# Optimization experiments

Measured on AMD Instinct MI355X. Metric: run time of the kernel, lower is better.

Reference implementation:

```python
"""One inference step (1 layer) of a hybrid decoder: parallel short gated convolution + mLSTM
matrix memory branches merged by per-channel sigmoid gates, then a squared-ReLU MLP, with
DeepNorm post-LayerNorm residuals. One set of weights serves two request groups.

Inputs:
  x_prompt    (BATCH, SEQ, D_MODEL)        new sequences, positions 0..SEQ-1
  x_sample    (DEC_BATCH, DEC_SEQ, D_MODEL) new tokens at positions PAST_LEN..PAST_LEN+DEC_SEQ-1
  state_conv  (DEPTH, DEC_BATCH, CONV_W-1, D_CONV)    last 2 rows of the conv input C*(W_h x)
  state_C     (DEPTH, DEC_BATCH, N_HEADS, D_HEAD, D_HEAD) stabilised mLSTM matrix memory (k x v)
  state_n     (DEPTH, DEC_BATCH, N_HEADS, D_HEAD)     stabilised mLSTM normaliser vector
  state_m     (DEPTH, DEC_BATCH, N_HEADS)             mLSTM running-max stabiliser
  weights with leading DEPTH axis (see setup_inputs).
Output tuple:
  (y_prompt (BATCH,SEQ,D_MODEL), y_sample (DEC_BATCH,DEC_SEQ,D_MODEL),
   conv_prompt (DEPTH,BATCH,CONV_W-1,D_CONV), conv_sample (DEPTH,DEC_BATCH,CONV_W-1,D_CONV),
   C_prompt (DEPTH,BATCH,N_HEADS,D_HEAD,D_HEAD), C_sample (DEPTH,DEC_BATCH,N_HEADS,D_HEAD,D_HEAD),
   n_prompt (DEPTH,BATCH,N_HEADS,D_HEAD), n_sample (DEPTH,DEC_BATCH,N_HEADS,D_HEAD),
   m_prompt (DEPTH,BATCH,N_HEADS), m_sample (DEPTH,DEC_BATCH,N_HEADS))
"""
import jax, jax.numpy as jnp
from jax import lax

D_MODEL = 1024
BATCH = 8
SEQ = 2048
DEPTH = 1
DEC_BATCH = 128
DEC_SEQ = 4

D_CONV = D_MODEL
CONV_W = 3
N_HEADS = 4
D_HEAD = D_MODEL // N_HEADS
D_MLSTM = N_HEADS * D_HEAD
D_FF = 4 * D_MODEL
CHUNK = 128
LN_EPS = 1e-5
ALPHA = (2.0 * DEPTH) ** 0.25
BETA = (8.0 * DEPTH) ** -0.25
F_BIAS_LO = 3.0
F_BIAS_HI = 6.0
D_IN = 3 * D_CONV + 4 * D_MLSTM + 2 * N_HEADS + 2 * D_MODEL


def _split_points():
    sizes = (D_CONV, D_CONV, D_CONV, D_MLSTM, D_MLSTM, D_MLSTM, D_MLSTM,
             N_HEADS, N_HEADS, D_MODEL, D_MODEL)
    pts, acc = [], 0
    for s in sizes[:-1]:
        acc += s
        pts.append(acc)
    return pts


def layer_norm(x, g, b):
    xf = x.astype(jnp.float32)
    mu = jnp.mean(xf, axis=-1, keepdims=True)
    xc = xf - mu
    var = jnp.mean(xc * xc, axis=-1, keepdims=True)
    y = xc * lax.rsqrt(var + LN_EPS) * g.astype(jnp.float32) + b.astype(jnp.float32)
    return y.astype(x.dtype)


def short_conv(u, buf, w):
    """Causal depthwise conv of width CONV_W. u (B,T,Dc), buf (B,CONV_W-1,Dc), w (CONV_W,Dc)."""
    T = u.shape[1]
    up = jnp.concatenate([buf.astype(u.dtype), u], axis=1)
    y = up[:, 0:T] * w[0]
    for j in range(1, CONV_W):
        y = y + up[:, j:j + T] * w[j]
    return y, up[:, -(CONV_W - 1):]


def mlstm_chunkwise(q, k, v, logi, logf, C0, n0, m0, chunk):
    """Exact per-token mLSTM in chunkwise-parallel form with running-max stabiliser.
    q,k,v (B,T,H,D) f32; logi, logf (B,T,H) f32; C0 (B,H,D,D); n0 (B,H,D); m0 (B,H).
    Returns h (B,T,H,D) and final (C, n, m) in stabilised form."""
    Bsz, T, H, D = q.shape
    nc = T // chunk
    L = chunk

    def to_chunks(a):
        return a.reshape(Bsz, nc, L, H, D).transpose(1, 0, 3, 2, 4)

    def g_chunks(a):
        return a.reshape(Bsz, nc, L, H).transpose(1, 0, 3, 2)

    mask = jnp.tril(jnp.ones((L, L), dtype=bool))

    def step(carry, xs):
        C, n, m = carry
        qc, kc, vc, ic, fc = xs
        b = jnp.cumsum(fc, axis=-1)
        inter = b + m[..., None]
        Dm = b[..., :, None] - b[..., None, :] + ic[..., None, :]
        Dm = jnp.where(mask, Dm, -jnp.inf)
        m_t = jnp.maximum(inter, jnp.max(Dm, axis=-1))
        w_inter = jnp.exp(inter - m_t)
        S = jnp.einsum('bhtd,bhsd->bhts', qc, kc) * jnp.exp(Dm - m_t[..., None])
        num = (w_inter[..., None] * jnp.einsum('bhtd,bhdv->bhtv', qc, C)
               + jnp.einsum('bhts,bhsv->bhtv', S, vc))
        den = w_inter * jnp.einsum('bhtd,bhd->bht', qc, n) + jnp.sum(S, axis=-1)
        h = num / jnp.maximum(jnp.abs(den), jnp.exp(-m_t))[..., None]
        m_new = m_t[..., -1]
        decay = jnp.exp(b[..., -1] + m - m_new)
        ws = jnp.exp(ic + b[..., -1:] - b - m_new[..., None])
        C_new = decay[..., None, None] * C + jnp.einsum('bhs,bhsd,bhsv->bhdv', ws, kc, vc)
        n_new = decay[..., None] * n + jnp.einsum('bhs,bhsd->bhd', ws, kc)
        return (C_new, n_new, m_new), h

    (C, n, m), hs = lax.scan(step, (C0, n0, m0),
                             (to_chunks(q), to_chunks(k), to_chunks(v), g_chunks(logi), g_chunks(logf)))
    h = hs.transpose(1, 0, 3, 2, 4).reshape(Bsz, T, H, D)
    return h, C, n, m


def hybrid_layer(x, conv_buf, C0, n0, m0, chunk, w_in, b_gate, conv_w, w_conv_out, mh_g,
                 w_m_out, w_o, ln1_g, ln1_b, w_ff1, w_ff2, ln2_g, ln2_b):
    Bsz, T, _ = x.shape
    f32 = jnp.float32
    z = x @ w_in
    (bg, cg, hc, q, k, v, o, ig, fg, gc, gm) = jnp.split(z, _split_points(), axis=-1)
    conv, new_buf = short_conv(cg * hc, conv_buf, conv_w)
    y_conv = (bg * conv) @ w_conv_out
    qf = q.reshape(Bsz, T, N_HEADS, D_HEAD).astype(f32)
    kf = k.reshape(Bsz, T, N_HEADS, D_HEAD).astype(f32) * (D_HEAD ** -0.5)
    vf = v.reshape(Bsz, T, N_HEADS, D_HEAD).astype(f32)
    bgf = b_gate.astype(f32)
    logi = ig.astype(f32) + bgf[:N_HEADS]
    logf = jax.nn.log_sigmoid(fg.astype(f32) + bgf[N_HEADS:])
    h, C, n, m = mlstm_chunkwise(qf, kf, vf, logi, logf, C0.astype(f32), n0.astype(f32),
                                 m0.astype(f32), chunk)
    mu = jnp.mean(h, axis=-1, keepdims=True)
    hc_ = h - mu
    h = hc_ * lax.rsqrt(jnp.mean(hc_ * hc_, axis=-1, keepdims=True) + LN_EPS)
    h = h.reshape(Bsz, T, D_MLSTM) * mh_g.astype(f32) * jax.nn.sigmoid(o.astype(f32))
    y_m = h.astype(x.dtype) @ w_m_out
    merged = jax.nn.sigmoid(gc) * y_conv + jax.nn.sigmoid(gm) * y_m
    x1 = layer_norm(ALPHA * x + merged @ w_o, ln1_g, ln1_b)
    hid = jnp.square(jax.nn.relu(x1 @ w_ff1))
    x2 = layer_norm(ALPHA * x1 + hid @ w_ff2, ln2_g, ln2_b)
    dt = x.dtype
    return x2, new_buf.astype(dt), C.astype(dt), n.astype(dt), m.astype(dt)


def setup_inputs(seed: int = 0) -> dict:
    key = jax.random.key(seed)
    ks = jax.random.split(key, 24)
    nrm = lambda kk, shape, s: jax.random.normal(kk, shape, jnp.float32) * s
    f_bias = jnp.linspace(F_BIAS_LO, F_BIAS_HI, N_HEADS, dtype=jnp.float32)
    b_gate = jnp.concatenate([
        nrm(ks[9], (DEPTH, N_HEADS), 0.1),
        f_bias[None, :] + nrm(ks[10], (DEPTH, N_HEADS), 0.1)], axis=-1)
    return {
        "x_prompt": nrm(ks[0], (BATCH, SEQ, D_MODEL), 1.0),
        "x_sample": nrm(ks[1], (DEC_BATCH, DEC_SEQ, D_MODEL), 1.0),
        "state_conv": nrm(ks[2], (DEPTH, DEC_BATCH, CONV_W - 1, D_CONV), 1.0),
        "state_C": nrm(ks[3], (DEPTH, DEC_BATCH, N_HEADS, D_HEAD, D_HEAD), 0.1),
        "state_n": nrm(ks[4], (DEPTH, DEC_BATCH, N_HEADS, D_HEAD), 0.1),
        "state_m": 1.0 + nrm(ks[5], (DEPTH, DEC_BATCH, N_HEADS), 0.5),
        "w_in": nrm(ks[6], (DEPTH, D_MODEL, D_IN), D_MODEL ** -0.5),
        "b_gate": b_gate,
        "conv_w": nrm(ks[7], (DEPTH, CONV_W, D_CONV), CONV_W ** -0.5),
        "w_conv_out": nrm(ks[8], (DEPTH, D_CONV, D_MODEL), BETA * D_CONV ** -0.5),
        "mh_g": 1.0 + nrm(ks[11], (DEPTH, D_MLSTM), 0.02),
        "w_m_out": nrm(ks[12], (DEPTH, D_MLSTM, D_MODEL), BETA * D_MLSTM ** -0.5),
        "w_o": nrm(ks[13], (DEPTH, D_MODEL, D_MODEL), BETA * D_MODEL ** -0.5),
        "ln1_g": 1.0 + nrm(ks[14], (DEPTH, D_MODEL), 0.02),
        "ln1_b": nrm(ks[15], (DEPTH, D_MODEL), 0.02),
        "w_ff1": nrm(ks[16], (DEPTH, D_MODEL, D_FF), BETA * D_MODEL ** -0.5),
        "w_ff2": nrm(ks[17], (DEPTH, D_FF, D_MODEL), BETA * D_FF ** -0.5),
        "ln2_g": 1.0 + nrm(ks[18], (DEPTH, D_MODEL), 0.02),
        "ln2_b": nrm(ks[19], (DEPTH, D_MODEL), 0.02),
    }


def reference(x_prompt, x_sample, state_conv, state_C, state_n, state_m, w_in, b_gate, conv_w,
              w_conv_out, mh_g, w_m_out, w_o, ln1_g, ln1_b, w_ff1, w_ff2, ln2_g, ln2_b):
    dt = x_prompt.dtype
    chunk_p = CHUNK if SEQ % CHUNK == 0 else SEQ
    xp, xs = x_prompt, x_sample
    cp_l, cs_l, Cp_l, Cs_l, np_l, ns_l, mp_l, ms_l = [], [], [], [], [], [], [], []
    for l in range(DEPTH):
        params = (w_in[l], b_gate[l], conv_w[l], w_conv_out[l], mh_g[l], w_m_out[l], w_o[l],
                  ln1_g[l], ln1_b[l], w_ff1[l], w_ff2[l], ln2_g[l], ln2_b[l])
        xp, cp, Cp, np_, mp = hybrid_layer(
            xp, jnp.zeros((BATCH, CONV_W - 1, D_CONV), dt),
            jnp.zeros((BATCH, N_HEADS, D_HEAD, D_HEAD), jnp.float32),
            jnp.zeros((BATCH, N_HEADS, D_HEAD), jnp.float32),
            jnp.zeros((BATCH, N_HEADS), jnp.float32), chunk_p, *params)
        xs, cs, Cs, ns, ms = hybrid_layer(
            xs, state_conv[l], state_C[l], state_n[l], state_m[l], DEC_SEQ, *params)
        cp_l.append(cp); cs_l.append(cs); Cp_l.append(Cp); Cs_l.append(Cs)
        np_l.append(np_); ns_l.append(ns); mp_l.append(mp); ms_l.append(ms)
    return (xp, xs, jnp.stack(cp_l), jnp.stack(cs_l), jnp.stack(Cp_l), jnp.stack(Cs_l),
            jnp.stack(np_l), jnp.stack(ns_l), jnp.stack(mp_l), jnp.stack(ms_l))
```

## Files before the change

kernel.hip:

```cpp
#include <hip/hip_runtime.h>
#include <hip/hip_cooperative_groups.h>
#include <cstdio>
namespace cg = cooperative_groups;

#ifndef PHMASK
#define PHMASK 1023
#endif
#ifndef MK_MULTI
#define MK_MULTI 0
#endif

#define LAS __attribute__((address_space(3)))
typedef unsigned short bf16_t;
typedef short bf16x8 __attribute__((ext_vector_type(8)));
typedef float f32x4 __attribute__((ext_vector_type(4)));
typedef float f32x2 __attribute__((ext_vector_type(2)));
typedef unsigned u32x4 __attribute__((ext_vector_type(4)));
typedef unsigned u32x2 __attribute__((ext_vector_type(2)));

constexpr int DM = 1024, NPROMPT = 8 * 2048, NSAMPLE = 128 * 4, NTOK = NPROMPT + NSAMPLE;
constexpr int SEQ = 2048, NH = 4, DH = 256, DFF = 4096, DIN = 9224, NZ = 9216, ZC = 8192;
constexpr float ALPHA = 1.189207115002721f;
constexpr float LN_EPS = 1e-5f;
constexpr int Z_BG = 0, Z_U = 1024, Z_Q = 2048, Z_K = 3072, Z_V = 4096, Z_O = 5120, Z_GC = 6144, Z_GM = 7168;
constexpr size_t O_Y = 0, O_CONVP = 17301504, O_CONVS = 17317888, O_CP = 17580032, O_CS = 19677184, O_NP = 53231616, O_NS = 53239808, O_MP = 53370880, O_MS = 53370912;
constexpr size_t SZ_ACT = (size_t)NTOK * DM * 2;
constexpr size_t WS_XB = 0;
constexpr size_t WS_WIN = WS_XB + SZ_ACT;
constexpr size_t WS_WC = WS_WIN + (size_t)NZ * DM * 2;
constexpr size_t WS_WM = WS_WC + (size_t)DM * DM * 2;
constexpr size_t WS_WO = WS_WM + (size_t)DM * DM * 2;
constexpr size_t WS_W1 = WS_WO + (size_t)DM * DM * 2;
constexpr size_t WS_W2 = WS_W1 + (size_t)DFF * DM * 2;
constexpr size_t WS_G = WS_W2 + (size_t)DFF * DM * 2;
constexpr size_t WS_Z = WS_G + (size_t)NTOK * 8 * 4;
constexpr size_t WS_HID = WS_Z;
constexpr size_t WS_R = WS_Z + (size_t)NTOK * DFF * 2;
constexpr size_t WS_KT = WS_Z + (size_t)NTOK * ZC * 2;
constexpr size_t WS_H = WS_KT + (size_t)32 * 256 * 2048 * 2;
constexpr size_t WS_AC = WS_H + SZ_ACT;
constexpr size_t WS_HN = WS_AC + SZ_ACT;
constexpr size_t WS_BAR = WS_HN + SZ_ACT;
constexpr size_t WS_END = WS_BAR + 16384;
constexpr int LDS_BYTES = 131072 + 16;

struct Params {
    const float *xp, *xs, *sconv, *sC, *sn, *sm, *w_in, *b_gate, *conv_w, *w_co, *mh_g, *w_mo, *w_o, *ln1g, *ln1b, *w_ff1, *w_ff2, *ln2g, *ln2b;
    float* out; unsigned char* ws; int ph_lo, ph_hi;
};

__device__ __forceinline__ unsigned cvt_pk_bf16(float lo, float hi) { unsigned r; asm volatile("v_cvt_pk_bf16_f32 %0, %1, %2" : "=v"(r) : "v"(lo), "v"(hi)); return r; }
__device__ __forceinline__ float bf_lo(unsigned w) { return __uint_as_float(w << 16); }
__device__ __forceinline__ float bf_hi(unsigned w) { return __uint_as_float(w & 0xffff0000u); }
__device__ __forceinline__ float bf2f(bf16_t b) { return __uint_as_float(((unsigned)b) << 16); }
__device__ __forceinline__ float sigmoidf_(float x) { return 1.0f / (1.0f + __expf(-x)); }
__device__ __forceinline__ float wave_sum(float v) {
#pragma unroll
    for (int o = 1; o < 64; o <<= 1) v += __shfl_xor(v, o);
    return v;
}
__device__ __forceinline__ const float* xrow(const Params& p, int r) { return r < NPROMPT ? p.xp + (size_t)r * DM : p.xs + (size_t)(r - NPROMPT) * DM; }
#define LDS_WAIT() asm volatile("s_waitcnt lgkmcnt(0)" ::: "memory")

#define XB_TMO      128
#define XB_XCNT(j)  (256  + 64 * (j))
#define XB_XSUB(j)  (1280 + 64 * (j))
#define XB_XGEN(j)  (2304 + 64 * (j))
#define XB_TOP      3328
#define XB_TOPGEN   3392
#define XCD_BAR_WORDS 3456
#define XB_SPIN_CAP (1u << 22)
__device__ __forceinline__ unsigned xb_ld(unsigned* p)              { return __hip_atomic_load(p, __ATOMIC_RELAXED, __HIP_MEMORY_SCOPE_AGENT); }
__device__ __forceinline__ unsigned xb_add(unsigned* p, unsigned v) { return __hip_atomic_fetch_add(p, v, __ATOMIC_RELAXED, __HIP_MEMORY_SCOPE_AGENT); }
__device__ __forceinline__ unsigned xb_xcc_id() { return (unsigned)__builtin_amdgcn_s_getreg((3 << 11) | 20) & 0xFu; }
#define XB_SPIN(cond, bar) do { unsigned _sp = 0; while (cond) { __builtin_amdgcn_s_sleep(1); \
    if ((++_sp & 255u) == 0u) { if (xb_ld(&(bar)[XB_TMO])) break; if (_sp > XB_SPIN_CAP) { atomicAdd(&(bar)[XB_TMO], 1u); break; } } } } while (0)
struct XcdBarrier { unsigned* bar; unsigned x; volatile LAS unsigned* st; };
__device__ __forceinline__ XcdBarrier xcd_barrier_post(unsigned* bar, volatile LAS unsigned* st) {
    XcdBarrier b; b.bar = bar; b.x = xb_xcc_id(); b.st = st;
    if (threadIdx.x == 0) (void)xb_add(&bar[XB_XCNT(b.x)], 1u);
    return b;
}
__device__ __forceinline__ void xcd_barrier_complete(unsigned* bar, unsigned x, unsigned& nloc, unsigned& nx) {
    const unsigned G = gridDim.x * gridDim.y * gridDim.z;
    unsigned sum, cnt, mine, sp = 0u;
    for (;;) {
        sum = 0u; cnt = 0u; mine = 0u;
#pragma unroll
        for (unsigned j = 0; j < 16; ++j) { const unsigned c = xb_ld(&bar[XB_XCNT(j)]); sum += c; cnt += (c > 0u) ? 1u : 0u; mine = (j == x) ? c : mine; }
        if (sum == G) break;
        __builtin_amdgcn_s_sleep(1);
        if ((++sp & 255u) == 0u) { if (xb_ld(&bar[XB_TMO])) break; if (sp > XB_SPIN_CAP) { atomicAdd(&bar[XB_TMO], 1u); break; } }
    }
    nloc = mine > 0u ? mine : 1u; nx = cnt > 0u ? cnt : 1u;
}
__device__ __forceinline__ void xcd_barrier(const XcdBarrier& b) {
    asm volatile("s_waitcnt vmcnt(0)" ::: "memory");
    __syncthreads();
    if (threadIdx.x == 0) {
        unsigned* bar = b.bar;
        __builtin_amdgcn_s_waitcnt(0);
        unsigned nloc = b.st[0], nx = b.st[1];
        if (nloc == 0u) { xcd_barrier_complete(bar, b.x, nloc, nx); b.st[0] = nloc; b.st[1] = nx; }
        const unsigned old = xb_add(&bar[XB_XSUB(b.x)], 1u);
        const unsigned gen = old / nloc;
        if (old + 1u == (gen + 1u) * nloc) {
            __builtin_amdgcn_fence(__ATOMIC_RELEASE, "agent");
            asm volatile("s_waitcnt vmcnt(0)" ::: "memory");
            const unsigned og = xb_add(&bar[XB_TOP], 1u);
            const unsigned tg = og / nx;
            if (og + 1u == (tg + 1u) * nx) xb_add(&bar[XB_TOPGEN], 1u);
            else XB_SPIN(xb_ld(&bar[XB_TOPGEN]) == tg, bar);
            __builtin_amdgcn_fence(__ATOMIC_ACQUIRE, "agent");
            xb_add(&bar[XB_XGEN(b.x)], 1u);
            asm volatile("s_waitcnt vmcnt(0)" ::: "memory");
        } else {
            XB_SPIN(xb_ld(&bar[XB_XGEN(b.x)]) == gen, bar);
            __builtin_amdgcn_fence(__ATOMIC_ACQUIRE, "agent");
            asm volatile("s_waitcnt vmcnt(0)" ::: "memory");
        }
    }
    __syncthreads();
}

namespace pg8 {
constexpr int BM = 256, BK = 64, HALF = 128, HTB = HALF * BK * 2, NXCD = 8, WGM = 8;
__host__ __device__ __forceinline__ int lds_byte(int r, int c) { const int st = (r >> 4) * 2 + (c >> 5), rr = r & 15, cc = c & 31, ob = rr * 64 + cc * 2; return st * 1024 + (ob ^ (((ob >> 9) & 1) << 5)); }
__host__ __device__ __forceinline__ void stage_rc(int b, int& R, int& C) { const int st = b / 1024, sb = b % 1024, swz = sb ^ (((sb >> 9) & 1) << 5); R = (st >> 1) * 16 + swz / 64; C = (st & 1) * 32 + (swz % 64) / 2; }
__host__ __device__ __forceinline__ int perm32(int rho) { const int n = rho >> 4, i = rho & 15; return 8 * (i >> 2) + 4 * n + (i & 3); }
struct Unit { int pm, pn; };
struct Gemm { const bf16_t* A; const bf16_t* Bt; int M, N, K; };
struct StaticOrder {
    int nM, nN, nwg, G, c;
    __device__ void init(int M, int N, int G_, int c_) { nM = M / BM; nN = N / BM; nwg = nM * nN; G = G_; c = c_; }
    __device__ bool next(int i, Unit& u) const {
        const long L = (long)i * G + c; if (L >= nwg) return false;
        int wgid = (int)L; { const int q = nwg / NXCD, r = nwg % NXCD, xcd = wgid % NXCD, off = wgid / NXCD; wgid = (xcd < r ? xcd * (q + 1) : r * (q + 1) + (xcd - r) * q) + off; }
        const int nig = WGM * nN, gid = wgid / nig, fm = gid * WGM, gsz = (nM - fm) < WGM ? (nM - fm) : WGM;
        u.pm = fm + ((wgid % nig) % gsz); u.pn = (wgid % nig) / gsz; return true;
    }
};

template <class Epi>
__device__ __forceinline__ void gemm_phase(LAS unsigned char* lds, const Gemm g, const StaticOrder& S, const Epi& E) {
    const int tid = threadIdx.x, wid = __builtin_amdgcn_readfirstlane(tid >> 6), lane = tid & 63, wr = wid >> 2, wc = wid & 3, fr = lane & 15, fq = lane >> 4;
    const int K = g.K, nt = K / BK;
    unsigned voffA[2], voffB[2];
#pragma unroll
    for (int i = 0; i < 2; ++i) { int R, C; stage_rc(tid * 16 + i * 8192, R, C); const int Rb = (R & ~31) + perm32(R & 31);
        voffA[i] = (unsigned)(R * K + C) * 2u; voffB[i] = (unsigned)(Rb * K + C) * 2u; }
    const size_t kstep = (size_t)(BK * 2);
    const size_t hstep = (size_t)HALF * K * 2;
    const size_t tstep = 2 * hstep;
    const unsigned ldsw = (unsigned)wid * 1024u;
    const int aoff = lds_byte(wr * 64 + fr, fq * 8), boff = lds_byte(wc * 32 + fr, fq * 8);
#define PG8_SA(b, h) (((b) * 2 + (h)) * HTB)
#define PG8_SB(b, h) ((4 + (b) * 2 + (h)) * HTB)
#define PG8_STAGE(bufoff, gbase, voff) do { _Pragma("unroll") for (int _i = 0; _i < 2; ++_i) \
        __builtin_amdgcn_global_load_lds((const unsigned*)((const char*)(gbase) + (voff)[_i]), (LAS unsigned*)(lds + (bufoff) + ldsw + _i * 8192), 16, 0, 0); } while (0)
#define PG8_LDA(dst, b, h) do { _Pragma("unroll") for (int m = 0; m < 4; ++m) _Pragma("unroll") for (int k = 0; k < 2; ++k) dst[m][k] = *(const LAS bf16x8*)(lds + PG8_SA(b, h) + aoff + m * 2048 + k * 1024); } while (0)
#define PG8_LDB(dst, b, h) do { _Pragma("unroll") for (int n = 0; n < 2; ++n) _Pragma("unroll") for (int k = 0; k < 2; ++k) dst[n][k] = *(const LAS bf16x8*)(lds + PG8_SB(b, h) + boff + n * 2048 + k * 1024); } while (0)
#define PG8_MMA(ai, bj, At, Bt) do { __builtin_amdgcn_s_setprio(1); _Pragma("unroll") for (int m = 0; m < 4; ++m) _Pragma("unroll") for (int n = 0; n < 2; ++n) _Pragma("unroll") for (int k = 0; k < 2; ++k) \
        acc[ai][bj][m][n] = __builtin_amdgcn_mfma_f32_16x16x32_bf16(Bt[n][k], At[m][k], acc[ai][bj][m][n], 0, 0, 0); __builtin_amdgcn_s_setprio(0); } while (0)
#define PG8_WAIT_V(n) asm volatile("s_waitcnt vmcnt(" #n ")" ::: "memory")
#define PG8_WAIT_L(n) asm volatile("s_waitcnt lgkmcnt(" #n ")" ::: "memory")
#define PG8_BAR __builtin_amdgcn_s_barrier()
#define PG8_SCHED __builtin_amdgcn_sched_barrier(0)
    Unit cur, nxt; int ui = 0;
    if (!S.next(0, cur)) return;
    f32x4 acc[2][2][4][2];
#pragma unroll
    for (int a = 0; a < 2; ++a)
#pragma unroll
        for (int b = 0; b < 2; ++b)
#pragma unroll
            for (int m = 0; m < 4; ++m)
#pragma unroll
                for (int n = 0; n < 2; ++n) acc[a][b][m][n] = (f32x4){0.f, 0.f, 0.f, 0.f};
    bf16x8 At[4][2], B0[2][2], B1[2][2];
    const char* cA = (const char*)g.A + (size_t)cur.pm * tstep; const char* cB = (const char*)g.Bt + (size_t)cur.pn * tstep;
    PG8_STAGE(PG8_SB(0, 0), cB, voffB); PG8_STAGE(PG8_SA(0, 0), cA, voffA); PG8_STAGE(PG8_SB(0, 1), cB + hstep, voffB); PG8_STAGE(PG8_SA(0, 1), cA + hstep, voffA);
    if (wr == 1) PG8_BAR;
    PG8_WAIT_V(4); PG8_BAR;
    PG8_STAGE(PG8_SB(1, 0), cB + kstep, voffB); PG8_STAGE(PG8_SA(1, 0), cA + kstep, voffA); PG8_STAGE(PG8_SB(1, 1), cB + hstep + kstep, voffB);
    PG8_WAIT_V(6); PG8_BAR;
    for (;;) {
        const bool has_next = S.next(ui + 1, nxt);
        const char* nA = has_next ? (const char*)g.A + (size_t)nxt.pm * tstep : cA; const char* nB = has_next ? (const char*)g.Bt + (size_t)nxt.pn * tstep : cB;
        for (int t = 0; t < nt; t += 2) {
            const bool last = (t == nt - 2);
            const char* a1 = cA + (size_t)(t + 1) * kstep;
            const char* a2 = last ? nA : cA + (size_t)(t + 2) * kstep; const char* b2 = last ? nB : cB + (size_t)(t + 2) * kstep;
            const char* a3 = a2 + kstep; const char* b3 = b2 + kstep;
            PG8_LDB(B0, 0, 0); PG8_SCHED; PG8_LDA(At, 0, 0); PG8_STAGE(PG8_SA(1, 1), a1 + hstep, voffA);
            PG8_WAIT_L(8); PG8_BAR; PG8_WAIT_L(0); PG8_MMA(0, 0, At, B0); PG8_BAR; PG8_SCHED;
            PG8_LDB(B1, 0, 1); PG8_STAGE(PG8_SB(0, 0), b2, voffB);
            PG8_BAR; PG8_WAIT_L(0); PG8_MMA(0, 1, At, B1); PG8_BAR;
            PG8_LDA(At, 0, 1); PG8_STAGE(PG8_SA(0, 0), a2, voffA);
            PG8_BAR; PG8_WAIT_L(0); PG8_MMA(1, 0, At, B0); PG8_BAR; PG8_SCHED;
            PG8_STAGE(PG8_SB(0, 1), b2 + hstep, voffB);
            PG8_WAIT_V(6); PG8_BAR; PG8_MMA(1, 1, At, B1); PG8_BAR;
            PG8_LDB(B0, 1, 0); PG8_SCHED; PG8_LDA(At, 1, 0); PG8_STAGE(PG8_SA(0, 1), a2 + hstep, voffA);
            PG8_WAIT_L(8); PG8_BAR; PG8_WAIT_L(0); PG8_MMA(0, 0, At, B0); PG8_BAR; PG8_SCHED;
            PG8_LDB(B1, 1, 1); PG8_STAGE(PG8_SB(1, 0), b3, voffB);
            PG8_BAR; PG8_WAIT_L(0); PG8_MMA(0, 1, At, B1); PG8_BAR;
            PG8_LDA(At, 1, 1); PG8_STAGE(PG8_SA(1, 0), a3, voffA);
            PG8_BAR; PG8_WAIT_L(0); PG8_MMA(1, 0, At, B0); PG8_BAR; PG8_SCHED;
            PG8_STAGE(PG8_SB(1, 1), b3 + hstep, voffB);
            PG8_WAIT_V(6); PG8_BAR; PG8_MMA(1, 1, At, B1); PG8_BAR;
        }
        E(acc, cur, wr, wc, fr, fq);
        if (!has_next) break;
#pragma unroll
        for (int a = 0; a < 2; ++a)
#pragma unroll
            for (int b = 0; b < 2; ++b)
#pragma unroll
                for (int m = 0; m < 4; ++m)
#pragma unroll
                    for (int n = 0; n < 2; ++n) acc[a][b][m][n] = (f32x4){0.f, 0.f, 0.f, 0.f};
        cur = nxt; cA = nA; cB = nB; ++ui;
    }
    PG8_WAIT_V(0);
    if (wr == 0) PG8_BAR;
    PG8_BAR;
#undef PG8_SA
#undef PG8_SB
#undef PG8_STAGE
#undef PG8_LDA
#undef PG8_LDB
#undef PG8_MMA
#undef PG8_WAIT_V
#undef PG8_WAIT_L
#undef PG8_BAR
#undef PG8_SCHED
}
}
using pg8::Unit;

#define EPI_LOOP_BEGIN \
    _Pragma("unroll") for (int ai = 0; ai < 2; ++ai) _Pragma("unroll") for (int m = 0; m < 4; ++m) { const int row = u.pm * 256 + ai * 128 + wr * 64 + m * 16 + fr; \
    _Pragma("unroll") for (int bj = 0; bj < 2; ++bj) { const int lc = bj * 128 + wc * 32 + 8 * fq; const f32x4 v0 = acc[ai][bj][m][0], v1 = acc[ai][bj][m][1];
#define EPI_LOOP_END } }

struct EpiZ {
    bf16_t* Z; bf16_t* KT;
    __device__ __forceinline__ void operator()(const f32x4 (&acc)[2][2][4][2], const Unit& u, int wr, int wc, int fr, int fq) const {
        const int pn = u.pn;
        if (pn >= 4 && pn < 12) {
#pragma unroll
            for (int ai = 0; ai < 2; ++ai)
#pragma unroll
                for (int m = 0; m < 4; ++m) { const int row = u.pm * 256 + ai * 128 + wr * 64 + m * 16 + fr;
                    const f32x4 a0 = acc[ai][0][m][0] * acc[ai][1][m][0], a1 = acc[ai][0][m][1] * acc[ai][1][m][1];
                    u32x4 w; w.x = cvt_pk_bf16(a0[0], a0[1]); w.y = cvt_pk_bf16(a0[2], a0[3]); w.z = cvt_pk_bf16(a1[0], a1[1]); w.w = cvt_pk_bf16(a1[2], a1[3]);
                    *(u32x4*)(Z + (size_t)row * ZC + Z_U + (pn - 4) * 128 + wc * 32 + 8 * fq) = w; }
            return;
        }
        const int zc0 = pn < 4 ? pn * 256 : Z_Q + (pn - 12) * 256;
        const int grp = pn < 4 ? -1 : (pn - 12) >> 2;
        EPI_LOOP_BEGIN
            f32x4 a0 = v0, a1 = v1;
            if (grp >= 3) {
#pragma unroll
                for (int j = 0; j < 4; ++j) { a0[j] = sigmoidf_(a0[j]); a1[j] = sigmoidf_(a1[j]); }
            }
            u32x4 w; w.x = cvt_pk_bf16(a0[0], a0[1]); w.y = cvt_pk_bf16(a0[2], a0[3]); w.z = cvt_pk_bf16(a1[0], a1[1]); w.w = cvt_pk_bf16(a1[2], a1[3]);
            *(u32x4*)(Z + (size_t)row * ZC + zc0 + lc) = w;
            if (grp == 1 && row < NPROMPT) {
                const int b = row >> 11, t = row & 2047, hd = (pn - 16) * 256 + lc;
                bf16_t* kt = KT + ((size_t)(b * 1024 + hd)) * SEQ + t;
                kt[0 * SEQ] = (bf16_t)(w.x & 0xffff); kt[1 * SEQ] = (bf16_t)(w.x >> 16); kt[2 * SEQ] = (bf16_t)(w.y & 0xffff); kt[3 * SEQ] = (bf16_t)(w.y >> 16);
                kt[4 * SEQ] = (bf16_t)(w.z & 0xffff); kt[5 * SEQ] = (bf16_t)(w.z >> 16); kt[6 * SEQ] = (bf16_t)(w.w & 0xffff); kt[7 * SEQ] = (bf16_t)(w.w >> 16);
            }
        EPI_LOOP_END
    }
};
struct EpiGate {
    bf16_t* O; const bf16_t* T; const bf16_t* Z; int gcol; int add;
    __device__ __forceinline__ void operator()(const f32x4 (&acc)[2][2][4][2], const Unit& u, int wr, int wc, int fr, int fq) const {
        EPI_LOOP_BEGIN
            const int col = u.pn * 256 + lc;
            const u32x4 gw = *(const u32x4*)(Z + (size_t)row * ZC + gcol + col);
            f32x4 a0, a1;
            a0[0] = bf_lo(gw.x) * v0[0]; a0[1] = bf_hi(gw.x) * v0[1]; a0[2] = bf_lo(gw.y) * v0[2]; a0[3] = bf_hi(gw.y) * v0[3];
            a1[0] = bf_lo(gw.z) * v1[0]; a1[1] = bf_hi(gw.z) * v1[1]; a1[2] = bf_lo(gw.w) * v1[2]; a1[3] = bf_hi(gw.w) * v1[3];
            if (add) { const u32x4 tw = *(const u32x4*)(T + (size_t)row * DM + col);
                a0[0] += bf_lo(tw.x); a0[1] += bf_hi(tw.x); a0[2] += bf_lo(tw.y); a0[3] += bf_hi(tw.y); a1[0] += bf_lo(tw.z); a1[1] += bf_hi(tw.z); a1[2] += bf_lo(tw.w); a1[3] += bf_hi(tw.w); }
            u32x4 w; w.x = cvt_pk_bf16(a0[0], a0[1]); w.y = cvt_pk_bf16(a0[2], a0[3]); w.z = cvt_pk_bf16(a1[0], a1[1]); w.w = cvt_pk_bf16(a1[2], a1[3]);
            *(u32x4*)(O + (size_t)row * DM + col) = w;
        EPI_LOOP_END
    }
};
struct EpiResX {
    float* R; const float* xp; const float* xs;
    __device__ __forceinline__ void operator()(const f32x4 (&acc)[2][2][4][2], const Unit& u, int wr, int wc, int fr, int fq) const {
        EPI_LOOP_BEGIN
            const int col = u.pn * 256 + lc;
            const float* xr = (row < NPROMPT ? xp + (size_t)row * DM : xs + (size_t)(row - NPROMPT) * DM) + col;
            const f32x4 x0 = *(const f32x4*)xr, x1 = *(const f32x4*)(xr + 4);
            *(f32x4*)(R + (size_t)row * DM + col) = x0 * ALPHA + v0; *(f32x4*)(R + (size_t)row * DM + col + 4) = x1 * ALPHA + v1;
        EPI_LOOP_END
    }
};
struct EpiResB {
    float* R; const bf16_t* X1;
    __device__ __forceinline__ void operator()(const f32x4 (&acc)[2][2][4][2], const Unit& u, int wr, int wc, int fr, int fq) const {
        EPI_LOOP_BEGIN
            const int col = u.pn * 256 + lc;
            const u32x4 xw = *(const u32x4*)(X1 + (size_t)row * DM + col);
            f32x4 a0, a1;
            a0[0] = bf_lo(xw.x) * ALPHA + v0[0]; a0[1] = bf_hi(xw.x) * ALPHA + v0[1]; a0[2] = bf_lo(xw.y) * ALPHA + v0[2]; a0[3] = bf_hi(xw.y) * ALPHA + v0[3];
            a1[0] = bf_lo(xw.z) * ALPHA + v1[0]; a1[1] = bf_hi(xw.z) * ALPHA + v1[1]; a1[2] = bf_lo(xw.w) * ALPHA + v1[2]; a1[3] = bf_hi(xw.w) * ALPHA + v1[3];
            *(f32x4*)(R + (size_t)row * DM + col) = a0; *(f32x4*)(R + (size_t)row * DM + col + 4) = a1;
        EPI_LOOP_END
    }
};
struct EpiHid {
    bf16_t* Hd;
    __device__ __forceinline__ void operator()(const f32x4 (&acc)[2][2][4][2], const Unit& u, int wr, int wc, int fr, int fq) const {
        EPI_LOOP_BEGIN
            const int col = u.pn * 256 + lc;
            f32x4 a0, a1;
#pragma unroll
            for (int j = 0; j < 4; ++j) { const float r0 = fmaxf(v0[j], 0.f), r1 = fmaxf(v1[j], 0.f); a0[j] = r0 * r0; a1[j] = r1 * r1; }
            u32x4 w; w.x = cvt_pk_bf16(a0[0], a0[1]); w.y = cvt_pk_bf16(a0[2], a0[3]); w.z = cvt_pk_bf16(a1[0], a1[1]); w.w = cvt_pk_bf16(a1[2], a1[3]);
            *(u32x4*)(Hd + (size_t)row * DFF + col) = w;
        EPI_LOOP_END
    }
};

__device__ __forceinline__ void transpose_item(const float* W, int ldw, int K, int src0, bf16_t* WT, int dst0, int kb, float scale, LAS float* scr, int lane) {
    const int k0 = kb * 64;
#pragma unroll 8
    for (int i = 0; i < 32; ++i) { const int kk = 2 * i + (lane >> 5); scr[kk * 33 + (lane & 31)] = W[(size_t)(k0 + kk) * ldw + src0 + (lane & 31)]; }
    LDS_WAIT();
    const int c = lane & 7;
#pragma unroll
    for (int j = 0; j < 4; ++j) { const int n = (lane >> 3) + 8 * j; const LAS float* s = scr + (8 * c) * 33 + n;
        u32x4 o; o.x = cvt_pk_bf16(s[0 * 33] * scale, s[1 * 33] * scale); o.y = cvt_pk_bf16(s[2 * 33] * scale, s[3 * 33] * scale);
        o.z = cvt_pk_bf16(s[4 * 33] * scale, s[5 * 33] * scale); o.w = cvt_pk_bf16(s[6 * 33] * scale, s[7 * 33] * scale);
        *(u32x4*)(WT + (size_t)(dst0 + n) * K + k0 + 8 * c) = o; }
    LDS_WAIT();
}
__device__ __forceinline__ void phase0(const Params& p, LAS unsigned char* lds) {
    const int tid = threadIdx.x, wid = tid >> 6, lane = tid & 63;
    const int gw = blockIdx.x * 8 + wid, NGW = gridDim.x * 8;
    LAS float* scr = (LAS float*)(lds + wid * 8704);
    LAS float* wg = (LAS float*)(lds + 73728);
    for (int e = tid; e < 2048; e += 512) { const int k = e >> 1, hf = e & 1; *(LAS f32x4*)(wg + k * 8 + hf * 4) = *(const f32x4*)(p.w_in + (size_t)k * DIN + 7168 + hf * 4); }
    __syncthreads();
    bf16_t* WIN = (bf16_t*)(p.ws + WS_WIN);
    constexpr int I_IN = 72 * 4 * 16, I_SQ = 32 * 16, I_F1 = 128 * 16, I_F2 = 32 * 64;
    constexpr int NITEMS = I_IN + 3 * I_SQ + I_F1 + I_F2;
    for (int it = gw; it < NITEMS; it += NGW) {
        int r = it;
        if (r < I_IN) { const int kb = r & 15, nb = r >> 4, g = nb >> 2, sub = nb & 3;
            int src; if (g < 8) src = g * 128; else if (g < 24) { const int pr = (g - 8) >> 1, hf = (g - 8) & 1; src = (hf ? 2048 : 1024) + pr * 128; } else if (g < 56) src = 3072 + (g - 24) * 128; else src = 7176 + (g - 56) * 128;
            const float sc = (g >= 32 && g < 40) ? 0.0625f : 1.0f;
            transpose_item(p.w_in, DIN, DM, src + sub * 32, WIN, g * 128 + sub * 32, kb, sc, scr, lane); continue; }
        r -= I_IN;
        if (r < 3 * I_SQ) { const int w = r / I_SQ, q = r % I_SQ, kb = q & 15, nb = q >> 4;
            const float* W = w == 0 ? p.w_co : (w == 1 ? p.w_mo : p.w_o); bf16_t* WT = (bf16_t*)(p.ws + (w == 0 ? WS_WC : (w == 1 ? WS_WM : WS_WO)));
            transpose_item(W, DM, DM, nb * 32, WT, nb * 32, kb, 1.0f, scr, lane); continue; }
        r -= 3 * I_SQ;
        if (r < I_F1) { const int kb = r & 15, nb = r >> 4; transpose_item(p.w_ff1, DFF, DM, nb * 32, (bf16_t*)(p.ws + WS_W1), nb * 32, kb, 1.0f, scr, lane); continue; }
        r -= I_F1;
        { const int kb = r & 63, nb = r >> 6; transpose_item(p.w_ff2, DM, DFF, nb * 32, (bf16_t*)(p.ws + WS_W2), nb * 32, kb, 1.0f, scr, lane); }
    }
    bf16_t* XB = (bf16_t*)(p.ws + WS_XB); float* G = (float*)(p.ws + WS_G);
    for (int r = gw; r < NTOK; r += NGW) {
        const float* xr = xrow(p, r);
        float g8[8];
#pragma unroll
        for (int j = 0; j < 8; ++j) g8[j] = 0.f;
#pragma unroll
        for (int j = 0; j < 4; ++j) { const int k = j * 256 + lane * 4; const f32x4 v = *(const f32x4*)(xr + k);
            u32x2 w; w.x = cvt_pk_bf16(v[0], v[1]); w.y = cvt_pk_bf16(v[2], v[3]); *(u32x2*)(XB + (size_t)r * DM + k) = w;
#pragma unroll
            for (int e = 0; e < 4; ++e) { const f32x4 wa = *(const LAS f32x4*)(wg + (k + e) * 8), wb = *(const LAS f32x4*)(wg + (k + e) * 8 + 4);
#pragma unroll
                for (int q = 0; q < 4; ++q) { g8[q] += v[e] * wa[q]; g8[4 + q] += v[e] * wb[q]; } } }
#pragma unroll
        for (int j = 0; j < 8; ++j) g8[j] = wave_sum(g8[j]);
        if (lane < 4) { G[(size_t)r * 8 + lane] = g8[0] * (lane == 0) + g8[1] * (lane == 1) + g8[2] * (lane == 2) + g8[3] * (lane == 3) + p.b_gate[lane]; }
        else if (lane < 8) { const float f = g8[4] * (lane == 4) + g8[5] * (lane == 5) + g8[6] * (lane == 6) + g8[7] * (lane == 7) + p.b_gate[lane];
            G[(size_t)r * 8 + lane] = fminf(f, 0.f) - log1pf(__expf(-fabsf(f))); }
    }
    __syncthreads();
}

constexpr int KS_LD = 264, VT_LD = 136;
constexpr int L_KSH = 0, L_CT = 128 * KS_LD * 2, L_VT = L_CT + 48 * KS_LD * 2, L_VW = L_VT + 48 * VT_LD * 2, L_SC = L_VW + 48 * VT_LD * 2;
__device__ __forceinline__ void mlstm_prompt_item(const Params& p, LAS unsigned char* lds, int bh, int vs) {
    const int tid = threadIdx.x, wid = __builtin_amdgcn_readfirstlane(tid >> 6), lane = tid & 63, li = lane & 15, kg = lane >> 4;
    const int b = bh >> 2, h = bh & 3, j0 = vs * 32;
    LAS bf16_t* Ksh = (LAS bf16_t*)(lds + L_KSH); LAS bf16_t* CTsh = (LAS bf16_t*)(lds + L_CT); LAS bf16_t* VTsh = (LAS bf16_t*)(lds + L_VT); LAS bf16_t* VWsh = (LAS bf16_t*)(lds + L_VW);
    LAS float* sA = (LAS float*)(lds + L_SC); LAS float* sG = sA + 128; LAS float* sB = sG + 128;
    const bf16_t* Z = (const bf16_t*)(p.ws + WS_Z); const bf16_t* KT = (const bf16_t*)(p.ws + WS_KT); const float* G = (const float*)(p.ws + WS_G); bf16_t* H = (bf16_t*)(p.ws + WS_H);
    for (int e = tid; e < 48 * KS_LD / 2; e += 512) ((LAS unsigned*)CTsh)[e] = 0u;
    for (int e = tid; e < 16 * VT_LD; e += 512) { const int rr = e / VT_LD; VTsh[32 * VT_LD + e] = rr == 0 ? (bf16_t)0x3F80 : (bf16_t)0; VWsh[32 * VT_LD + e] = 0; }
    f32x4 Cacc[2][3];
#pragma unroll
    for (int db = 0; db < 2; ++db)
#pragma unroll
        for (int jb = 0; jb < 3; ++jb) Cacc[db][jb] = (f32x4){0.f, 0.f, 0.f, 0.f};
    float m_prev = 0.f;
    for (int c = 0; c < 16; ++c) {
        const int tok0 = b * SEQ + c * 128;
        u32x4 kp[8];
#pragma unroll
        for (int i = 0; i < 8; ++i) { const int pc = i * 512 + tid, row = pc >> 5, c8 = pc & 31; kp[i] = *(const u32x4*)(Z + (size_t)(tok0 + row) * ZC + Z_K + h * 256 + c8 * 8); }
        const int vs_s = tid >> 2, vs_q = tid & 3;
        const u32x4 vp = *(const u32x4*)(Z + (size_t)(tok0 + vs_s) * ZC + Z_V + h * 256 + j0 + vs_q * 8);
        bf16x8 qf[8];
#pragma unroll
        for (int kk = 0; kk < 8; ++kk) qf[kk] = *(const bf16x8*)(Z + (size_t)(tok0 + 16 * wid + li) * ZC + Z_Q + h * 256 + kk * 32 + kg * 8);
        bf16x8 ktf[2][4];
#pragma unroll
        for (int db = 0; db < 2; ++db)
#pragma unroll
            for (int k2 = 0; k2 < 4; ++k2) ktf[db][k2] = *(const bf16x8*)(KT + ((size_t)(bh * 256 + (2 * wid + db) * 16 + li)) * SEQ + c * 128 + k2 * 32 + kg * 8);
        if (wid == 0) {
            const float i0 = G[(size_t)(tok0 + lane) * 8 + h], f0 = G[(size_t)(tok0 + lane) * 8 + 4 + h];
            const float i1 = G[(size_t)(tok0 + 64 + lane) * 8 + h], f1 = G[(size_t)(tok0 + 64 + lane) * 8 + 4 + h];
            float b0 = f0, b1 = f1;
#pragma unroll
            for (int o = 1; o < 64; o <<= 1) { const float t0 = __shfl_up(b0, o), t1 = __shfl_up(b1, o); if (lane >= o) { b0 += t0; b1 += t1; } }
            b1 += __shfl(b0, 63);
            const float a0 = i0 - b0, a1 = i1 - b1;
            float p0 = a0, p1 = a1;
#pragma unroll
            for (int o = 1; o < 64; o <<= 1) { const float t0 = __shfl_up(p0, o), t1 = __shfl_up(p1, o); if (lane >= o) { p0 = fmaxf(p0, t0); p1 = fmaxf(p1, t1); } }
            p1 = fmaxf(p1, __shfl(p0, 63));
            sA[lane] = a0; sA[64 + lane] = a1; sG[lane] = fmaxf(m_prev, p0); sG[64 + lane] = fmaxf(m_prev, p1); sB[lane] = b0; sB[64 + lane] = b1;
        }
        __syncthreads();
        const float g_last = sG[127], b_last = sB[127];
#pragma unroll
        for (int i = 0; i < 8; ++i) { const int pc = i * 512 + tid, row = pc >> 5, c8 = pc & 31; *(LAS u32x4*)(Ksh + row * KS_LD + c8 * 8) = kp[i]; }
        {
            const float wsv = __expf(sA[vs_s] - g_last);
            const unsigned vw[4] = {vp.x, vp.y, vp.z, vp.w};
#pragma unroll
            for (int e = 0; e < 4; ++e) { const int j = vs_q * 8 + 2 * e; const float lo = bf_lo(vw[e]), hi = bf_hi(vw[e]);
                VTsh[j * VT_LD + vs_s] = (bf16_t)(vw[e] & 0xffff); VTsh[(j + 1) * VT_LD + vs_s] = (bf16_t)(vw[e] >> 16);
                const unsigned sw = cvt_pk_bf16(lo * wsv, hi * wsv);
                VWsh[j * VT_LD + vs_s] = (bf16_t)(sw & 0xffff); VWsh[(j + 1) * VT_LD + vs_s] = (bf16_t)(sw >> 16); }
            if (vs_q == 0) VWsh[32 * VT_LD + vs_s] = (bf16_t)(cvt_pk_bf16(wsv, 0.f) & 0xffff);
        }
        __syncthreads();
        {
            const int t_loc = 16 * wid + li;
            const float g_t = sG[t_loc], b_t = sB[t_loc];
            f32x4 ST[8];
#pragma unroll
            for (int sb = 0; sb < 8; ++sb) { ST[sb] = (f32x4){0.f, 0.f, 0.f, 0.f};
                if (sb <= wid) {
#pragma unroll
                    for (int kk = 0; kk < 8; ++kk) { const bf16x8 kf = *(const LAS bf16x8*)(Ksh + (sb * 16 + li) * KS_LD + kk * 32 + kg * 8);
                        ST[sb] = __builtin_amdgcn_mfma_f32_16x16x32_bf16(kf, qf[kk], ST[sb], 0, 0, 0); }
                    const f32x4 av = *(const LAS f32x4*)(sA + sb * 16 + kg * 4);
#pragma unroll
                    for (int r = 0; r < 4; ++r) { const float wgt = __expf(av[r] - g_t); const bool ok = (sb < wid) || (kg * 4 + r <= li); ST[sb][r] = ok ? ST[sb][r] * wgt : 0.f; }
                } }
            f32x4 nt[3], it[3];
#pragma unroll
            for (int jb = 0; jb < 3; ++jb) { nt[jb] = (f32x4){0.f, 0.f, 0.f, 0.f}; it[jb] = (f32x4){0.f, 0.f, 0.f, 0.f}; }
#pragma unroll
            for (int k2 = 0; k2 < 4; ++k2) if (2 * k2 <= wid) {
                u32x4 pw; pw.x = cvt_pk_bf16(ST[2 * k2][0], ST[2 * k2][1]); pw.y = cvt_pk_bf16(ST[2 * k2][2], ST[2 * k2][3]);
                pw.z = cvt_pk_bf16(ST[2 * k2 + 1][0], ST[2 * k2 + 1][1]); pw.w = cvt_pk_bf16(ST[2 * k2 + 1][2], ST[2 * k2 + 1][3]);
                bf16x8 pf; __builtin_memcpy(&pf, &pw, 16);
#pragma unroll
                for (int jb = 0; jb < 3; ++jb) { const LAS bf16_t* vr = VTsh + (jb * 16 + li) * VT_LD + k2 * 32 + kg * 4;
                    u32x4 vw4; const u32x2 lo = *(const LAS u32x2*)vr, hi = *(const LAS u32x2*)(vr + 16); vw4.x = lo.x; vw4.y = lo.y; vw4.z = hi.x; vw4.w = hi.y;
                    bf16x8 vf; __builtin_memcpy(&vf, &vw4, 16);
                    nt[jb] = __builtin_amdgcn_mfma_f32_16x16x32_bf16(vf, pf, nt[jb], 0, 0, 0); } }
#pragma unroll
            for (int kk = 0; kk < 8; ++kk)
#pragma unroll
                for (int jb = 0; jb < 3; ++jb) { const bf16x8 cf = *(const LAS bf16x8*)(CTsh + (jb * 16 + li) * KS_LD + kk * 32 + kg * 8);
                    it[jb] = __builtin_amdgcn_mfma_f32_16x16x32_bf16(cf, qf[kk], it[jb], 0, 0, 0); }
            const float w_int = __expf(m_prev - g_t);
#pragma unroll
            for (int jb = 0; jb < 3; ++jb) nt[jb] = nt[jb] + it[jb] * w_int;
            const float den = __shfl(nt[2][0], li);
            const float rden = 1.0f / fmaxf(fabsf(den), __expf(-(b_t + g_t)));
#pragma unroll
            for (int jb = 0; jb < 2; ++jb) { u32x2 w; w.x = cvt_pk_bf16(nt[jb][0] * rden, nt[jb][1] * rden); w.y = cvt_pk_bf16(nt[jb][2] * rden, nt[jb][3] * rden);
                *(u32x2*)(H + (size_t)(tok0 + t_loc) * DM + h * 256 + j0 + jb * 16 + kg * 4) = w; }
        }
        __syncthreads();
        {
            const float decay = __expf(m_prev - g_last);
#pragma unroll
            for (int db = 0; db < 2; ++db)
#pragma unroll
                for (int jb = 0; jb < 3; ++jb) Cacc[db][jb] = Cacc[db][jb] * decay;
#pragma unroll
            for (int k2 = 0; k2 < 4; ++k2)
#pragma unroll
                for (int jb = 0; jb < 3; ++jb) { const bf16x8 vf = *(const LAS bf16x8*)(VWsh + (jb * 16 + li) * VT_LD + k2 * 32 + kg * 8);
#pragma unroll
                    for (int db = 0; db < 2; ++db) Cacc[db][jb] = __builtin_amdgcn_mfma_f32_16x16x32_bf16(ktf[db][k2], vf, Cacc[db][jb], 0, 0, 0); }
#pragma unroll
            for (int db = 0; db < 2; ++db)
#pragma unroll
                for (int jb = 0; jb < 3; ++jb) { u32x2 w; w.x = cvt_pk_bf16(Cacc[db][jb][0], Cacc[db][jb][1]); w.y = cvt_pk_bf16(Cacc[db][jb][2], Cacc[db][jb][3]);
                    *(LAS u32x2*)(CTsh + (jb * 16 + li) * KS_LD + (2 * wid + db) * 16 + kg * 4) = w; }
            m_prev = b_last + g_last;
        }
    }
#pragma unroll
    for (int db = 0; db < 2; ++db) { const int d0 = (2 * wid + db) * 16 + kg * 4;
#pragma unroll
        for (int jb = 0; jb < 2; ++jb)
#pragma unroll
            for (int r = 0; r < 4; ++r) p.out[O_CP + ((size_t)(bh * 256 + d0 + r)) * 256 + j0 + jb * 16 + li] = Cacc[db][jb][r];
        if (vs == 0 && li == 0) {
#pragma unroll
            for (int r = 0; r < 4; ++r) p.out[O_NP + (size_t)bh * 256 + d0 + r] = Cacc[db][2][r]; } }
    if (vs == 0 && tid == 0) p.out[O_MP + bh] = m_prev;
    __syncthreads();
}

__device__ __forceinline__ void mlstm_sample_item(const Params& p, LAS unsigned char* lds, int item) {
    const int tid = threadIdx.x, bs = item >> 2, h = item & 3, tok0 = NPROMPT + bs * 4;
    LAS float* sq = (LAS float*)lds; LAS float* sk = sq + 1024; LAS float* sv = sk + 1024; LAS float* sn0 = sv + 1024; LAS float* sdot = sn0 + 256; LAS float* sc = sdot + 32; LAS float* sred = sc + 64;
    const bf16_t* Z = (const bf16_t*)(p.ws + WS_Z); const float* G = (const float*)(p.ws + WS_G); bf16_t* H = (bf16_t*)(p.ws + WS_H);
    for (int e = tid; e < 3072; e += 512) { const int which = e >> 10, idx = e & 1023, t = idx >> 8, d = idx & 255;
        sq[e] = bf2f(Z[(size_t)(tok0 + t) * ZC + Z_Q + which * 1024 + h * 256 + d]); }
    if (tid < 256) sn0[tid] = p.sn[(size_t)item * 256 + tid];
    __syncthreads();
    {
        const int id = tid >> 4, part = tid & 15;
        if (id < 20) { const LAS float* va = id < 16 ? sq + (id >> 2) * 256 : sq + (id - 16) * 256; const LAS float* vb = id < 16 ? sk + (id & 3) * 256 : sn0;
            float s = 0.f;
#pragma unroll
            for (int e = 0; e < 16; ++e) s += va[part * 16 + e] * vb[part * 16 + e];
            s += __shfl_xor(s, 8); s += __shfl_xor(s, 4); s += __shfl_xor(s, 2); s += __shfl_xor(s, 1);
            if (part == 0) sdot[id] = s; }
    }
    __syncthreads();
    if (tid == 0) {
        const float m0 = p.sm[item];
        float li_[4], lf_[4], bb[4], aa[4], gg[4];
#pragma unroll
        for (int s = 0; s < 4; ++s) { li_[s] = G[(size_t)(tok0 + s) * 8 + h]; lf_[s] = G[(size_t)(tok0 + s) * 8 + 4 + h]; }
        float cum = 0.f, pm = m0;
#pragma unroll
        for (int s = 0; s < 4; ++s) { cum += lf_[s]; bb[s] = cum; aa[s] = li_[s] - cum; pm = fmaxf(pm, aa[s]); gg[s] = pm; }
#pragma unroll
        for (int t = 0; t < 4; ++t) { const float wi = __expf(m0 - gg[t]); float den = wi * sdot[16 + t];
#pragma unroll
            for (int s = 0; s < 4; ++s) { const float S = s <= t ? sdot[t * 4 + s] * __expf(aa[s] - gg[t]) : 0.f; sc[16 + t * 4 + s] = S; den += S; }
            sc[t] = wi; sc[12 + t] = 1.0f / fmaxf(fabsf(den), __expf(-(bb[t] + gg[t]))); }
#pragma unroll
        for (int s = 0; s < 4; ++s) sc[4 + s] = __expf(aa[s] - gg[3]);
        sc[8] = __expf(m0 - gg[3]); sc[9] = bb[3] + gg[3];
    }
    __syncthreads();
    const float decay = sc[8]; const float ws0 = sc[4], ws1 = sc[5], ws2 = sc[6], ws3 = sc[7];
    const int c4 = tid & 63, rw = tid >> 6, col = c4 * 4;
    const f32x4 v0 = *(const LAS f32x4*)(sv + col), v1 = *(const LAS f32x4*)(sv + 256 + col), v2 = *(const LAS f32x4*)(sv + 512 + col), v3 = *(const LAS f32x4*)(sv + 768 + col);
    f32x4 a0 = {0.f, 0.f, 0.f, 0.f}, a1 = a0, a2 = a0, a3 = a0;
    const float* C0 = p.sC + (size_t)item * 65536; float* C1 = p.out + O_CS + (size_t)item * 65536;
#pragma unroll 8
    for (int r = 0; r < 32; ++r) { const int d = rw * 32 + r;
        const f32x4 cv = *(const f32x4*)(C0 + (size_t)d * 256 + col);
        a0 += cv * sq[d]; a1 += cv * sq[256 + d]; a2 += cv * sq[512 + d]; a3 += cv * sq[768 + d];
        const f32x4 cn = cv * decay + v0 * (ws0 * sk[d]) + v1 * (ws1 * sk[256 + d]) + v2 * (ws2 * sk[512 + d]) + v3 * (ws3 * sk[768 + d]);
        *(f32x4*)(C1 + (size_t)d * 256 + col) = cn; }
    *(LAS f32x4*)(sred + (rw * 4 + 0) * 256 + col) = a0; *(LAS f32x4*)(sred + (rw * 4 + 1) * 256 + col) = a1; *(LAS f32x4*)(sred + (rw * 4 + 2) * 256 + col) = a2; *(LAS f32x4*)(sred + (rw * 4 + 3) * 256 + col) = a3;
    __syncthreads();
#pragma unroll
    for (int e = 0; e < 2; ++e) { const int o = tid + 512 * e, t = o >> 8, cx = o & 255;
        float inter = 0.f;
#pragma unroll
        for (int w = 0; w < 8; ++w) inter += sred[(w * 4 + t) * 256 + cx];
        float num = sc[t] * inter;
#pragma unroll
        for (int s = 0; s < 4; ++s) num += sc[16 + t * 4 + s] * sv[s * 256 + cx];
        H[(size_t)(tok0 + t) * DM + h * 256 + cx] = (bf16_t)(cvt_pk_bf16(num * sc[12 + t], 0.f) & 0xffff); }
    if (tid < 256) p.out[O_NS + (size_t)item * 256 + tid] = decay * sn0[tid] + ws0 * sk[tid] + ws1 * sk[256 + tid] + ws2 * sk[512 + tid] + ws3 * sk[768 + tid];
    if (tid == 0) p.out[O_MS + item] = sc[9];
    __syncthreads();
}

__device__ __forceinline__ void conv_items(const Params& p) {
    const bf16_t* Z = (const bf16_t*)(p.ws + WS_Z); bf16_t* AC = (bf16_t*)(p.ws + WS_AC);
    const int gt = blockIdx.x * 512 + threadIdx.x, NG = gridDim.x * 512;
    for (int unit = gt; unit < NTOK * 128; unit += NG) {
        const int r = unit >> 7, ch = (unit & 127) * 8;
        const u32x4 uw = *(const u32x4*)(Z + (size_t)r * ZC + Z_U + ch), bw = *(const u32x4*)(Z + (size_t)r * ZC + Z_BG + ch);
        float u0[8], u1[8], u2[8], bg[8];
        const unsigned uu[4] = {uw.x, uw.y, uw.z, uw.w}, bb[4] = {bw.x, bw.y, bw.z, bw.w};
#pragma unroll
        for (int e = 0; e < 4; ++e) { u2[2 * e] = bf_lo(uu[e]); u2[2 * e + 1] = bf_hi(uu[e]); bg[2 * e] = bf_lo(bb[e]); bg[2 * e + 1] = bf_hi(bb[e]); }
        const bool prompt = r < NPROMPT; const int t = prompt ? (r & 2047) : ((r - NPROMPT) & 3); const int bs = (r - NPROMPT) >> 2;
        if (t >= 1) { const u32x4 w = *(const u32x4*)(Z + (size_t)(r - 1) * ZC + Z_U + ch); const unsigned q[4] = {w.x, w.y, w.z, w.w};
#pragma unroll
            for (int e = 0; e < 4; ++e) { u1[2 * e] = bf_lo(q[e]); u1[2 * e + 1] = bf_hi(q[e]); } }
        else if (prompt) {
#pragma unroll
            for (int e = 0; e < 8; ++e) u1[e] = 0.f; }
        else { const float* sp = p.sconv + ((size_t)bs * 2 + 1) * DM + ch;
#pragma unroll
            for (int e = 0; e < 8; ++e) u1[e] = sp[e]; }
        if (t >= 2) { const u32x4 w = *(const u32x4*)(Z + (size_t)(r - 2) * ZC + Z_U + ch); const unsigned q[4] = {w.x, w.y, w.z, w.w};
#pragma unroll
            for (int e = 0; e < 4; ++e) { u0[2 * e] = bf_lo(q[e]); u0[2 * e + 1] = bf_hi(q[e]); } }
        else if (prompt) {
#pragma unroll
            for (int e = 0; e < 8; ++e) u0[e] = 0.f; }
        else { const float* sp = p.sconv + ((size_t)bs * 2 + t) * DM + ch;
#pragma unroll
            for (int e = 0; e < 8; ++e) u0[e] = sp[e]; }
        float o[8];
#pragma unroll
        for (int e = 0; e < 8; ++e) o[e] = bg[e] * (p.conv_w[ch + e] * u0[e] + p.conv_w[DM + ch + e] * u1[e] + p.conv_w[2 * DM + ch + e] * u2[e]);
        u32x4 w; w.x = cvt_pk_bf16(o[0], o[1]); w.y = cvt_pk_bf16(o[2], o[3]); w.z = cvt_pk_bf16(o[4], o[5]); w.w = cvt_pk_bf16(o[6], o[7]);
        *(u32x4*)(AC + (size_t)r * DM + ch) = w;
        float* so = nullptr;
        if (prompt) { if (t >= SEQ - 2) so = p.out + O_CONVP + ((size_t)(r >> 11) * 2 + (t - (SEQ - 2))) * DM + ch; }
        else if (t >= 2) so = p.out + O_CONVS + ((size_t)bs * 2 + (t - 2)) * DM + ch;
        if (so) {
#pragma unroll
            for (int e = 0; e < 8; ++e) so[e] = u2[e]; }
    }
}

__device__ __forceinline__ void hn_items(const Params& p) {
    const bf16_t* Z = (const bf16_t*)(p.ws + WS_Z); const bf16_t* H = (const bf16_t*)(p.ws + WS_H); bf16_t* HN = (bf16_t*)(p.ws + WS_HN);
    const int lane = threadIdx.x & 63, gw = blockIdx.x * 8 + (threadIdx.x >> 6), NGW = gridDim.x * 8, c0 = lane * 16;
    f32x4 mg[4];
#pragma unroll
    for (int j = 0; j < 4; ++j) mg[j] = *(const f32x4*)(p.mh_g + c0 + 4 * j);
    for (int r = gw; r < NTOK; r += NGW) {
        const u32x4 h0 = *(const u32x4*)(H + (size_t)r * DM + c0), h1 = *(const u32x4*)(H + (size_t)r * DM + c0 + 8);
        const u32x4 o0 = *(const u32x4*)(Z + (size_t)r * ZC + Z_O + c0), o1 = *(const u32x4*)(Z + (size_t)r * ZC + Z_O + c0 + 8);
        const unsigned hw[8] = {h0.x, h0.y, h0.z, h0.w, h1.x, h1.y, h1.z, h1.w}, ow[8] = {o0.x, o0.y, o0.z, o0.w, o1.x, o1.y, o1.z, o1.w};
        float v[16]; float s = 0.f;
#pragma unroll
        for (int e = 0; e < 8; ++e) { v[2 * e] = bf_lo(hw[e]); v[2 * e + 1] = bf_hi(hw[e]); s += v[2 * e] + v[2 * e + 1]; }
        s += __shfl_xor(s, 1); s += __shfl_xor(s, 2); s += __shfl_xor(s, 4); s += __shfl_xor(s, 8);
        const float mean = s * (1.0f / 256.0f); float q = 0.f;
#pragma unroll
        for (int e = 0; e < 16; ++e) { v[e] -= mean; q += v[e] * v[e]; }
        q += __shfl_xor(q, 1); q += __shfl_xor(q, 2); q += __shfl_xor(q, 4); q += __shfl_xor(q, 8);
        const float rstd = 1.0f / sqrtf(q * (1.0f / 256.0f) + LN_EPS);
        unsigned ww[8];
#pragma unroll
        for (int e = 0; e < 8; ++e) { const float g0 = mg[(2 * e) >> 2][(2 * e) & 3], g1 = mg[(2 * e + 1) >> 2][(2 * e + 1) & 3];
            ww[e] = cvt_pk_bf16(v[2 * e] * rstd * g0 * bf_lo(ow[e]), v[2 * e + 1] * rstd * g1 * bf_hi(ow[e])); }
        u32x4 w0, w1; w0.x = ww[0]; w0.y = ww[1]; w0.z = ww[2]; w0.w = ww[3]; w1.x = ww[4]; w1.y = ww[5]; w1.z = ww[6]; w1.w = ww[7];
        *(u32x4*)(HN + (size_t)r * DM + c0) = w0; *(u32x4*)(HN + (size_t)r * DM + c0 + 8) = w1;
    }
}

template <bool OUT_F32>
__device__ __forceinline__ void ln_rows(const float* R, const float* gam, const float* bet, void* out) {
    const int lane = threadIdx.x & 63, gw = blockIdx.x * 8 + (threadIdx.x >> 6), NGW = gridDim.x * 8;
    f32x4 gv[4], bv[4];
#pragma unroll
    for (int j = 0; j < 4; ++j) { gv[j] = *(const f32x4*)(gam + j * 256 + lane * 4); bv[j] = *(const f32x4*)(bet + j * 256 + lane * 4); }
    for (int r = gw; r < NTOK; r += NGW) {
        f32x4 v[4]; float s = 0.f;
#pragma unroll
        for (int j = 0; j < 4; ++j) { v[j] = *(const f32x4*)(R + (size_t)r * DM + j * 256 + lane * 4); s += (v[j][0] + v[j][1]) + (v[j][2] + v[j][3]); }
        const float mean = wave_sum(s) * (1.0f / DM); float q = 0.f;
#pragma unroll
        for (int j = 0; j < 4; ++j) { v[j] = v[j] - mean; q += (v[j][0] * v[j][0] + v[j][1] * v[j][1]) + (v[j][2] * v[j][2] + v[j][3] * v[j][3]); }
        const float rstd = 1.0f / sqrtf(wave_sum(q) * (1.0f / DM) + LN_EPS);
#pragma unroll
        for (int j = 0; j < 4; ++j) { const f32x4 y = v[j] * rstd * gv[j] + bv[j];
            if (OUT_F32) *(f32x4*)((float*)out + (size_t)r * DM + j * 256 + lane * 4) = y;
            else { u32x2 w; w.x = cvt_pk_bf16(y[0], y[1]); w.y = cvt_pk_bf16(y[2], y[3]); *(u32x2*)((bf16_t*)out + (size_t)r * DM + j * 256 + lane * 4) = w; } }
    }
}

__global__ void __launch_bounds__(512, 2) mega(Params p) {
    extern __shared__ __attribute__((aligned(16))) unsigned char shm_raw[];
    LAS unsigned char* lds = (LAS unsigned char*)shm_raw;
    const int G = gridDim.x, c = blockIdx.x;
    unsigned char* ws = p.ws;
    volatile LAS unsigned* xst = (volatile LAS unsigned*)(lds + 131072);
    if (threadIdx.x == 0) { xst[0] = 0u; xst[1] = 0u; }
    __syncthreads();
    const XcdBarrier xb = xcd_barrier_post((unsigned*)(ws + WS_BAR), xst);
    if (p.ph_hi > 64) cg::this_grid().sync();
#if MK_MULTI
#define PH_SYNC(k)
#else
#define PH_SYNC(k) do { if (p.ph_lo <= (k) && (k) + 1 < p.ph_hi) xcd_barrier(xb); } while (0)
#endif
#define PH_ON(k) (((PHMASK >> (k)) & 1) && p.ph_lo <= (k) && (k) < p.ph_hi)
#ifndef REPMASK
#define REPMASK 0
#endif
    if (PH_ON(0)) phase0(p, lds);
    PH_SYNC(0);
    if (PH_ON(1)) { pg8::StaticOrder S; S.init(NTOK, NZ, G, c); pg8::Gemm g{(const bf16_t*)(ws + WS_XB), (const bf16_t*)(ws + WS_WIN), NTOK, NZ, DM};
        EpiZ E{(bf16_t*)(ws + WS_Z), (bf16_t*)(ws + WS_KT)}; pg8::gemm_phase(lds, g, S, E); }
    PH_SYNC(1);
    if (PH_ON(2)) {
        for (int it = c; it < 256; it += G) { const int xcd = it & 7, idx = it >> 3; mlstm_prompt_item(p, lds, xcd * 4 + (idx >> 3), idx & 7); }
        for (int it = c; it < 512; it += G) mlstm_sample_item(p, lds, it);
        conv_items(p);
    }
    PH_SYNC(2);
    if (PH_ON(3)) { hn_items(p);
        pg8::StaticOrder S; S.init(NTOK, DM, G, c); pg8::Gemm g{(const bf16_t*)(ws + WS_AC), (const bf16_t*)(ws + WS_WC), NTOK, DM, DM};
        EpiGate E{(bf16_t*)(ws + WS_XB), nullptr, (const bf16_t*)(ws + WS_Z), Z_GC, 0}; pg8::gemm_phase(lds, g, S, E); }
    PH_SYNC(3);
    if (PH_ON(4)) { pg8::StaticOrder S; S.init(NTOK, DM, G, c); pg8::Gemm g{(const bf16_t*)(ws + WS_HN), (const bf16_t*)(ws + WS_WM), NTOK, DM, DM};
        EpiGate E{(bf16_t*)(ws + WS_AC), (const bf16_t*)(ws + WS_XB), (const bf16_t*)(ws + WS_Z), Z_GM, 1}; pg8::gemm_phase(lds, g, S, E); }
    PH_SYNC(4);
    if (PH_ON(5)) { pg8::StaticOrder S; S.init(NTOK, DM, G, c); pg8::Gemm g{(const bf16_t*)(ws + WS_AC), (const bf16_t*)(ws + WS_WO), NTOK, DM, DM};
        EpiResX E{(float*)(ws + WS_R), p.xp, p.xs}; pg8::gemm_phase(lds, g, S, E); }
    PH_SYNC(5);
    if (PH_ON(6)) ln_rows<false>((const float*)(ws + WS_R), p.ln1g, p.ln1b, ws + WS_H);
    PH_SYNC(6);
    if (PH_ON(7)) { pg8::StaticOrder S; S.init(NTOK, DFF, G, c); pg8::Gemm g{(const bf16_t*)(ws + WS_H), (const bf16_t*)(ws + WS_W1), NTOK, DFF, DM};
        EpiHid E{(bf16_t*)(ws + WS_HID)}; pg8::gemm_phase(lds, g, S, E); }
    PH_SYNC(7);
    if (PH_ON(8)) { pg8::StaticOrder S; S.init(NTOK, DM, G, c); pg8::Gemm g{(const bf16_t*)(ws + WS_HID), (const bf16_t*)(ws + WS_W2), NTOK, DM, DFF};
        EpiResB E{(float*)(ws + WS_R), (const bf16_t*)(ws + WS_H)}; pg8::gemm_phase(lds, g, S, E); }
    PH_SYNC(8);
    if (PH_ON(9)) ln_rows<true>((const float*)(ws + WS_R), p.ln2g, p.ln2b, p.out + O_Y);
}

extern "C" void kernel_launch(void* const* d_in, const int* in_sizes, int n_in, void* d_out, int out_size, void* d_ws, size_t ws_size, hipStream_t stream) {
    static int grid = 0;
    if (grid == 0) {
        if (n_in != 19 || ws_size < WS_END) { fprintf(stderr, "kernel_launch: unexpected inputs (n_in %d, ws %zu, need %zu)\n", n_in, ws_size, (size_t)WS_END); grid = -1; return; }
        int dev = 0, cus = 0, per_cu = 0;
        hipGetDevice(&dev); hipDeviceGetAttribute(&cus, hipDeviceAttributeMultiprocessorCount, dev);
        hipFuncSetAttribute((const void*)mega, hipFuncAttributeMaxDynamicSharedMemorySize, LDS_BYTES);
        hipOccupancyMaxActiveBlocksPerMultiprocessor(&per_cu, (const void*)mega, 512, LDS_BYTES);
        if (per_cu < 1 || cus < 1) { fprintf(stderr, "kernel_launch: occupancy query says %d blocks/CU on %d CUs\n", per_cu, cus); grid = -1; return; }
        grid = cus;
    }
    if (grid < 0) return;
    Params p{};
    const float** f = (const float**)&p;
    for (int i = 0; i < 19; ++i) f[i] = (const float*)d_in[i];
    p.out = (float*)d_out; p.ws = (unsigned char*)d_ws;
#if MK_MULTI
    for (int ph = 0; ph < 10; ++ph) for (int rep = 0; rep < ((REPMASK >> ph) & 1) + 1; ++rep) { p.ph_lo = ph; p.ph_hi = ph + 1; hipLaunchKernelGGL(mega, dim3(grid), dim3(512), LDS_BYTES, stream, p); }
#else
    p.ph_lo = 0; p.ph_hi = 10;
    if (hipMemsetAsync((char*)d_ws + WS_BAR, 0, 16384, stream) != hipSuccess) { fprintf(stderr, "memset failed\n"); return; }
    void* args[] = {&p};
    hipError_t e = hipLaunchCooperativeKernel((const void*)mega, dim3(grid), dim3(512), args, LDS_BYTES, stream);
    if (e != hipSuccess) fprintf(stderr, "cooperative launch failed: %s (grid %d)\n", hipGetErrorString(e), grid);
#endif
}
```

Before: 1.361 ms.

## Store q/k/v head-major, prefetch next chunk in mLSTM, batch conv and C-state loads

The input-projection epilogue now writes q, k and v into separate head-major buffers, so each (batch, head) slice is contiguous, and the Z buffer shrinks from 8192 to 5120 columns. The prompt mLSTM loop issues the next chunk's k, v, q and gate loads early so they overlap the current chunk's compute. The sample mLSTM streams C-state rows with nontemporal, double-buffered loads and stores. The conv pass holds the conv weights in registers and batches four rows of loads per iteration. The aim is to cut strided global traffic and hide memory latency, at the cost of extra workspace and more register pressure.

Result: faster. 1.287 ms (-5.4%).

```diff
diff --git a/kernel.hip b/kernel.hip
--- a/kernel.hip
+++ b/kernel.hip
@@ -19,10 +19,11 @@
 typedef unsigned u32x2 __attribute__((ext_vector_type(2)));
 
 constexpr int DM = 1024, NPROMPT = 8 * 2048, NSAMPLE = 128 * 4, NTOK = NPROMPT + NSAMPLE;
-constexpr int SEQ = 2048, NH = 4, DH = 256, DFF = 4096, DIN = 9224, NZ = 9216, ZC = 8192;
+constexpr int SEQ = 2048, NH = 4, DH = 256, DFF = 4096, DIN = 9224, NZ = 9216, ZC = 5120;
 constexpr float ALPHA = 1.189207115002721f;
 constexpr float LN_EPS = 1e-5f;
-constexpr int Z_BG = 0, Z_U = 1024, Z_Q = 2048, Z_K = 3072, Z_V = 4096, Z_O = 5120, Z_GC = 6144, Z_GM = 7168;
+constexpr int Z_BG = 0, Z_U = 1024, Z_O = 2048, Z_GC = 3072, Z_GM = 4096;
+constexpr int HM_SAMPLE0 = 32 * 2048;
 constexpr size_t O_Y = 0, O_CONVP = 17301504, O_CONVS = 17317888, O_CP = 17580032, O_CS = 19677184, O_NP = 53231616, O_NS = 53239808, O_MP = 53370880, O_MS = 53370912;
 constexpr size_t SZ_ACT = (size_t)NTOK * DM * 2;
 constexpr size_t WS_XB = 0;
@@ -36,7 +37,8 @@
 constexpr size_t WS_Z = WS_G + (size_t)NTOK * 8 * 4;
 constexpr size_t WS_HID = WS_Z;
 constexpr size_t WS_R = WS_Z + (size_t)NTOK * DFF * 2;
-constexpr size_t WS_KT = WS_Z + (size_t)NTOK * ZC * 2;
+constexpr size_t WS_QKV = WS_Z + (size_t)NTOK * ZC * 2;
+constexpr size_t WS_KT = WS_QKV + 3 * SZ_ACT;
 constexpr size_t WS_H = WS_KT + (size_t)32 * 256 * 2048 * 2;
 constexpr size_t WS_AC = WS_H + SZ_ACT;
 constexpr size_t WS_HN = WS_AC + SZ_ACT;
@@ -244,7 +246,7 @@
 #define EPI_LOOP_END } }
 
 struct EpiZ {
-    bf16_t* Z; bf16_t* KT;
+    bf16_t* Z; bf16_t* QKV; bf16_t* KT;
     __device__ __forceinline__ void operator()(const f32x4 (&acc)[2][2][4][2], const Unit& u, int wr, int wc, int fr, int fq) const {
         const int pn = u.pn;
         if (pn >= 4 && pn < 12) {
@@ -257,22 +259,31 @@
                     *(u32x4*)(Z + (size_t)row * ZC + Z_U + (pn - 4) * 128 + wc * 32 + 8 * fq) = w; }
             return;
         }
-        const int zc0 = pn < 4 ? pn * 256 : Z_Q + (pn - 12) * 256;
-        const int grp = pn < 4 ? -1 : (pn - 12) >> 2;
+        if (pn >= 12 && pn < 24) {
+            const int grp = (pn - 12) >> 2, hh = (pn - 12) & 3;
+            bf16_t* dst = QKV + (size_t)grp * NTOK * DM;
+            EPI_LOOP_BEGIN
+                const size_t rr = row < NPROMPT ? (size_t)((row >> 11) * 4 + hh) * SEQ + (row & 2047) : (size_t)HM_SAMPLE0 + (size_t)(((row - NPROMPT) >> 2) * 4 + hh) * 4 + ((row - NPROMPT) & 3);
+                u32x4 w; w.x = cvt_pk_bf16(v0[0], v0[1]); w.y = cvt_pk_bf16(v0[2], v0[3]); w.z = cvt_pk_bf16(v1[0], v1[1]); w.w = cvt_pk_bf16(v1[2], v1[3]);
+                *(u32x4*)(dst + rr * 256 + lc) = w;
+                if (grp == 1 && row < NPROMPT) {
+                    bf16_t* kt = KT + ((size_t)(((row >> 11) * 4 + hh) * 256 + lc)) * SEQ + (row & 2047);
+                    kt[0 * SEQ] = (bf16_t)(w.x & 0xffff); kt[1 * SEQ] = (bf16_t)(w.x >> 16); kt[2 * SEQ] = (bf16_t)(w.y & 0xffff); kt[3 * SEQ] = (bf16_t)(w.y >> 16);
+                    kt[4 * SEQ] = (bf16_t)(w.z & 0xffff); kt[5 * SEQ] = (bf16_t)(w.z >> 16); kt[6 * SEQ] = (bf16_t)(w.w & 0xffff); kt[7 * SEQ] = (bf16_t)(w.w >> 16);
+                }
+            EPI_LOOP_END
+            return;
+        }
+        const int zc0 = pn < 4 ? pn * 256 : Z_O + (pn - 24) * 256;
+        const bool sg = pn >= 24;
         EPI_LOOP_BEGIN
             f32x4 a0 = v0, a1 = v1;
-            if (grp >= 3) {
+            if (sg) {
 #pragma unroll
                 for (int j = 0; j < 4; ++j) { a0[j] = sigmoidf_(a0[j]); a1[j] = sigmoidf_(a1[j]); }
             }
             u32x4 w; w.x = cvt_pk_bf16(a0[0], a0[1]); w.y = cvt_pk_bf16(a0[2], a0[3]); w.z = cvt_pk_bf16(a1[0], a1[1]); w.w = cvt_pk_bf16(a1[2], a1[3]);
             *(u32x4*)(Z + (size_t)row * ZC + zc0 + lc) = w;
-            if (grp == 1 && row < NPROMPT) {
-                const int b = row >> 11, t = row & 2047, hd = (pn - 16) * 256 + lc;
-                bf16_t* kt = KT + ((size_t)(b * 1024 + hd)) * SEQ + t;
-                kt[0 * SEQ] = (bf16_t)(w.x & 0xffff); kt[1 * SEQ] = (bf16_t)(w.x >> 16); kt[2 * SEQ] = (bf16_t)(w.y & 0xffff); kt[3 * SEQ] = (bf16_t)(w.y >> 16);
-                kt[4 * SEQ] = (bf16_t)(w.z & 0xffff); kt[5 * SEQ] = (bf16_t)(w.z >> 16); kt[6 * SEQ] = (bf16_t)(w.w & 0xffff); kt[7 * SEQ] = (bf16_t)(w.w >> 16);
-            }
         EPI_LOOP_END
     }
 };
@@ -397,7 +408,8 @@
     const int b = bh >> 2, h = bh & 3, j0 = vs * 32;
     LAS bf16_t* Ksh = (LAS bf16_t*)(lds + L_KSH); LAS bf16_t* CTsh = (LAS bf16_t*)(lds + L_CT); LAS bf16_t* VTsh = (LAS bf16_t*)(lds + L_VT); LAS bf16_t* VWsh = (LAS bf16_t*)(lds + L_VW);
     LAS float* sA = (LAS float*)(lds + L_SC); LAS float* sG = sA + 128; LAS float* sB = sG + 128;
-    const bf16_t* Z = (const bf16_t*)(p.ws + WS_Z); const bf16_t* KT = (const bf16_t*)(p.ws + WS_KT); const float* G = (const float*)(p.ws + WS_G); bf16_t* H = (bf16_t*)(p.ws + WS_H);
+    const bf16_t* QH = (const bf16_t*)(p.ws + WS_QKV) + (size_t)bh * SEQ * 256; const bf16_t* KH = QH + (size_t)NTOK * DM; const bf16_t* VH = KH + (size_t)NTOK * DM;
+    const bf16_t* KT = (const bf16_t*)(p.ws + WS_KT) + (size_t)bh * 256 * SEQ; const float* G = (const float*)(p.ws + WS_G) + (size_t)b * SEQ * 8; bf16_t* H = (bf16_t*)(p.ws + WS_H);
     for (int e = tid; e < 48 * KS_LD / 2; e += 512) ((LAS unsigned*)CTsh)[e] = 0u;
     for (int e = tid; e < 16 * VT_LD; e += 512) { const int rr = e / VT_LD; VTsh[32 * VT_LD + e] = rr == 0 ? (bf16_t)0x3F80 : (bf16_t)0; VWsh[32 * VT_LD + e] = 0; }
     f32x4 Cacc[2][3];
@@ -406,34 +418,28 @@
 #pragma unroll
         for (int jb = 0; jb < 3; ++jb) Cacc[db][jb] = (f32x4){0.f, 0.f, 0.f, 0.f};
     float m_prev = 0.f;
+    const int vs_s = tid >> 2, vs_q = tid & 3;
+    u32x4 kp[8]; u32x4 vp; bf16x8 qf[8]; float gi0 = 0.f, gf0 = 0.f, gi1 = 0.f, gf1 = 0.f;
+#pragma unroll
+    for (int i = 0; i < 8; ++i) kp[i] = *(const u32x4*)(KH + (size_t)(i * 512 + tid) * 8);
+    vp = *(const u32x4*)(VH + (size_t)vs_s * 256 + j0 + vs_q * 8);
+#pragma unroll
+    for (int kk = 0; kk < 8; ++kk) qf[kk] = *(const bf16x8*)(QH + (size_t)(16 * wid + li) * 256 + kk * 32 + kg * 8);
+    if (wid == 0) { gi0 = G[(size_t)lane * 8 + h]; gf0 = G[(size_t)lane * 8 + 4 + h]; gi1 = G[(size_t)(64 + lane) * 8 + h]; gf1 = G[(size_t)(64 + lane) * 8 + 4 + h]; }
     for (int c = 0; c < 16; ++c) {
-        const int tok0 = b * SEQ + c * 128;
-        u32x4 kp[8];
-#pragma unroll
-        for (int i = 0; i < 8; ++i) { const int pc = i * 512 + tid, row = pc >> 5, c8 = pc & 31; kp[i] = *(const u32x4*)(Z + (size_t)(tok0 + row) * ZC + Z_K + h * 256 + c8 * 8); }
-        const int vs_s = tid >> 2, vs_q = tid & 3;
-        const u32x4 vp = *(const u32x4*)(Z + (size_t)(tok0 + vs_s) * ZC + Z_V + h * 256 + j0 + vs_q * 8);
-        bf16x8 qf[8];
-#pragma unroll
-        for (int kk = 0; kk < 8; ++kk) qf[kk] = *(const bf16x8*)(Z + (size_t)(tok0 + 16 * wid + li) * ZC + Z_Q + h * 256 + kk * 32 + kg * 8);
-        bf16x8 ktf[2][4];
-#pragma unroll
-        for (int db = 0; db < 2; ++db)
-#pragma unroll
-            for (int k2 = 0; k2 < 4; ++k2) ktf[db][k2] = *(const bf16x8*)(KT + ((size_t)(bh * 256 + (2 * wid + db) * 16 + li)) * SEQ + c * 128 + k2 * 32 + kg * 8);
+        const int t0 = c * 128, tn = (c < 15 ? c + 1 : c) * 128;
         if (wid == 0) {
-            const float i0 = G[(size_t)(tok0 + lane) * 8 + h], f0 = G[(size_t)(tok0 + lane) * 8 + 4 + h];
-            const float i1 = G[(size_t)(tok0 + 64 + lane) * 8 + h], f1 = G[(size_t)(tok0 + 64 + lane) * 8 + 4 + h];
-            float b0 = f0, b1 = f1;
-#pragma unroll
-            for (int o = 1; o < 64; o <<= 1) { const float t0 = __shfl_up(b0, o), t1 = __shfl_up(b1, o); if (lane >= o) { b0 += t0; b1 += t1; } }
+            float b0 = gf0, b1 = gf1;
+#pragma unroll
+            for (int o = 1; o < 64; o <<= 1) { const float x0 = __shfl_up(b0, o), x1 = __shfl_up(b1, o); if (lane >= o) { b0 += x0; b1 += x1; } }
             b1 += __shfl(b0, 63);
-            const float a0 = i0 - b0, a1 = i1 - b1;
+            const float a0 = gi0 - b0, a1 = gi1 - b1;
             float p0 = a0, p1 = a1;
 #pragma unroll
-            for (int o = 1; o < 64; o <<= 1) { const float t0 = __shfl_up(p0, o), t1 = __shfl_up(p1, o); if (lane >= o) { p0 = fmaxf(p0, t0); p1 = fmaxf(p1, t1); } }
+            for (int o = 1; o < 64; o <<= 1) { const float x0 = __shfl_up(p0, o), x1 = __shfl_up(p1, o); if (lane >= o) { p0 = fmaxf(p0, x0); p1 = fmaxf(p1, x1); } }
             p1 = fmaxf(p1, __shfl(p0, 63));
             sA[lane] = a0; sA[64 + lane] = a1; sG[lane] = fmaxf(m_prev, p0); sG[64 + lane] = fmaxf(m_prev, p1); sB[lane] = b0; sB[64 + lane] = b1;
+            gi0 = G[(size_t)(tn + lane) * 8 + h]; gf0 = G[(size_t)(tn + lane) * 8 + 4 + h]; gi1 = G[(size_t)(tn + 64 + lane) * 8 + h]; gf1 = G[(size_t)(tn + 64 + lane) * 8 + 4 + h];
         }
         __syncthreads();
         const float g_last = sG[127], b_last = sB[127];
@@ -449,7 +455,15 @@
                 VWsh[j * VT_LD + vs_s] = (bf16_t)(sw & 0xffff); VWsh[(j + 1) * VT_LD + vs_s] = (bf16_t)(sw >> 16); }
             if (vs_q == 0) VWsh[32 * VT_LD + vs_s] = (bf16_t)(cvt_pk_bf16(wsv, 0.f) & 0xffff);
         }
+#pragma unroll
+        for (int i = 0; i < 8; ++i) kp[i] = *(const u32x4*)(KH + (size_t)tn * 256 + (size_t)(i * 512 + tid) * 8);
+        vp = *(const u32x4*)(VH + (size_t)(tn + vs_s) * 256 + j0 + vs_q * 8);
         __syncthreads();
+        bf16x8 ktf[2][4];
+#pragma unroll
+        for (int db = 0; db < 2; ++db)
+#pragma unroll
+            for (int k2 = 0; k2 < 4; ++k2) ktf[db][k2] = *(const bf16x8*)(KT + (size_t)((2 * wid + db) * 16 + li) * SEQ + t0 + k2 * 32 + kg * 8);
         {
             const int t_loc = 16 * wid + li;
             const float g_t = sG[t_loc], b_t = sB[t_loc];
@@ -482,6 +496,8 @@
 #pragma unroll
                 for (int jb = 0; jb < 3; ++jb) { const bf16x8 cf = *(const LAS bf16x8*)(CTsh + (jb * 16 + li) * KS_LD + kk * 32 + kg * 8);
                     it[jb] = __builtin_amdgcn_mfma_f32_16x16x32_bf16(cf, qf[kk], it[jb], 0, 0, 0); }
+#pragma unroll
+            for (int kk = 0; kk < 8; ++kk) qf[kk] = *(const bf16x8*)(QH + (size_t)(tn + 16 * wid + li) * 256 + kk * 32 + kg * 8);
             const float w_int = __expf(m_prev - g_t);
 #pragma unroll
             for (int jb = 0; jb < 3; ++jb) nt[jb] = nt[jb] + it[jb] * w_int;
@@ -489,7 +505,7 @@
             const float rden = 1.0f / fmaxf(fabsf(den), __expf(-(b_t + g_t)));
 #pragma unroll
             for (int jb = 0; jb < 2; ++jb) { u32x2 w; w.x = cvt_pk_bf16(nt[jb][0] * rden, nt[jb][1] * rden); w.y = cvt_pk_bf16(nt[jb][2] * rden, nt[jb][3] * rden);
-                *(u32x2*)(H + (size_t)(tok0 + t_loc) * DM + h * 256 + j0 + jb * 16 + kg * 4) = w; }
+                *(u32x2*)(H + (size_t)(b * SEQ + t0 + t_loc) * DM + h * 256 + j0 + jb * 16 + kg * 4) = w; }
         }
         __syncthreads();
         {
@@ -528,9 +544,14 @@
 __device__ __forceinline__ void mlstm_sample_item(const Params& p, LAS unsigned char* lds, int item) {
     const int tid = threadIdx.x, bs = item >> 2, h = item & 3, tok0 = NPROMPT + bs * 4;
     LAS float* sq = (LAS float*)lds; LAS float* sk = sq + 1024; LAS float* sv = sk + 1024; LAS float* sn0 = sv + 1024; LAS float* sdot = sn0 + 256; LAS float* sc = sdot + 32; LAS float* sred = sc + 64;
-    const bf16_t* Z = (const bf16_t*)(p.ws + WS_Z); const float* G = (const float*)(p.ws + WS_G); bf16_t* H = (bf16_t*)(p.ws + WS_H);
-    for (int e = tid; e < 3072; e += 512) { const int which = e >> 10, idx = e & 1023, t = idx >> 8, d = idx & 255;
-        sq[e] = bf2f(Z[(size_t)(tok0 + t) * ZC + Z_Q + which * 1024 + h * 256 + d]); }
+    const bf16_t* QS = (const bf16_t*)(p.ws + WS_QKV) + ((size_t)HM_SAMPLE0 + (size_t)item * 4) * 256;
+    const float* G = (const float*)(p.ws + WS_G); bf16_t* H = (bf16_t*)(p.ws + WS_H);
+    const int c4 = tid & 63, rw = tid >> 6, col = c4 * 4;
+    const float* C0 = p.sC + (size_t)item * 65536 + (size_t)(rw * 32) * 256 + col; float* C1 = p.out + O_CS + (size_t)item * 65536 + (size_t)(rw * 32) * 256 + col;
+    f32x4 cv[8];
+#pragma unroll
+    for (int j = 0; j < 8; ++j) cv[j] = __builtin_nontemporal_load((const f32x4*)(C0 + j * 256));
+    for (int e = tid; e < 3072; e += 512) { const int which = e >> 10, idx = e & 1023; sq[e] = bf2f(QS[(size_t)which * NTOK * DM + idx]); }
     if (tid < 256) sn0[tid] = p.sn[(size_t)item * 256 + tid];
     __syncthreads();
     {
@@ -562,16 +583,25 @@
     }
     __syncthreads();
     const float decay = sc[8]; const float ws0 = sc[4], ws1 = sc[5], ws2 = sc[6], ws3 = sc[7];
-    const int c4 = tid & 63, rw = tid >> 6, col = c4 * 4;
     const f32x4 v0 = *(const LAS f32x4*)(sv + col), v1 = *(const LAS f32x4*)(sv + 256 + col), v2 = *(const LAS f32x4*)(sv + 512 + col), v3 = *(const LAS f32x4*)(sv + 768 + col);
     f32x4 a0 = {0.f, 0.f, 0.f, 0.f}, a1 = a0, a2 = a0, a3 = a0;
-    const float* C0 = p.sC + (size_t)item * 65536; float* C1 = p.out + O_CS + (size_t)item * 65536;
-#pragma unroll 8
-    for (int r = 0; r < 32; ++r) { const int d = rw * 32 + r;
-        const f32x4 cv = *(const f32x4*)(C0 + (size_t)d * 256 + col);
-        a0 += cv * sq[d]; a1 += cv * sq[256 + d]; a2 += cv * sq[512 + d]; a3 += cv * sq[768 + d];
-        const f32x4 cn = cv * decay + v0 * (ws0 * sk[d]) + v1 * (ws1 * sk[256 + d]) + v2 * (ws2 * sk[512 + d]) + v3 * (ws3 * sk[768 + d]);
-        *(f32x4*)(C1 + (size_t)d * 256 + col) = cn; }
+#pragma unroll
+    for (int rb = 0; rb < 4; ++rb) {
+        f32x4 cn[8];
+        if (rb < 3) {
+#pragma unroll
+            for (int j = 0; j < 8; ++j) cn[j] = __builtin_nontemporal_load((const f32x4*)(C0 + ((rb + 1) * 8 + j) * 256));
+        }
+#pragma unroll
+        for (int j = 0; j < 8; ++j) { const int d = rw * 32 + rb * 8 + j; const f32x4 x = cv[j];
+            a0 += x * sq[d]; a1 += x * sq[256 + d]; a2 += x * sq[512 + d]; a3 += x * sq[768 + d];
+            const f32x4 y = x * decay + v0 * (ws0 * sk[d]) + v1 * (ws1 * sk[256 + d]) + v2 * (ws2 * sk[512 + d]) + v3 * (ws3 * sk[768 + d]);
+            __builtin_nontemporal_store(y, (f32x4*)(C1 + (rb * 8 + j) * 256)); }
+        if (rb < 3) {
+#pragma unroll
+            for (int j = 0; j < 8; ++j) cv[j] = cn[j];
+        }
+    }
     *(LAS f32x4*)(sred + (rw * 4 + 0) * 256 + col) = a0; *(LAS f32x4*)(sred + (rw * 4 + 1) * 256 + col) = a1; *(LAS f32x4*)(sred + (rw * 4 + 2) * 256 + col) = a2; *(LAS f32x4*)(sred + (rw * 4 + 3) * 256 + col) = a3;
     __syncthreads();
 #pragma unroll
@@ -588,46 +618,52 @@
     __syncthreads();
 }
 
+__device__ __forceinline__ void conv_unit(const Params& p, const bf16_t* Z, bf16_t* AC, int r, int ch, const float (&cw)[24], u32x4 uw, u32x4 bw, u32x4 w1, u32x4 w2) {
+    float u0[8], u1[8], u2[8], bg[8];
+    const unsigned uu[4] = {uw.x, uw.y, uw.z, uw.w}, bb[4] = {bw.x, bw.y, bw.z, bw.w}, q1[4] = {w1.x, w1.y, w1.z, w1.w}, q2[4] = {w2.x, w2.y, w2.z, w2.w};
+#pragma unroll
+    for (int e = 0; e < 4; ++e) { u2[2 * e] = bf_lo(uu[e]); u2[2 * e + 1] = bf_hi(uu[e]); bg[2 * e] = bf_lo(bb[e]); bg[2 * e + 1] = bf_hi(bb[e]);
+        u1[2 * e] = bf_lo(q1[e]); u1[2 * e + 1] = bf_hi(q1[e]); u0[2 * e] = bf_lo(q2[e]); u0[2 * e + 1] = bf_hi(q2[e]); }
+    const bool prompt = r < NPROMPT; const int t = prompt ? (r & 2047) : ((r - NPROMPT) & 3); const int bs = (r - NPROMPT) >> 2;
+    if (t < 1) { if (prompt) {
+#pragma unroll
+            for (int e = 0; e < 8; ++e) u1[e] = 0.f; }
+        else { const float* sp = p.sconv + ((size_t)bs * 2 + 1) * DM + ch;
+#pragma unroll
+            for (int e = 0; e < 8; ++e) u1[e] = sp[e]; } }
+    if (t < 2) { if (prompt) {
+#pragma unroll
+            for (int e = 0; e < 8; ++e) u0[e] = 0.f; }
+        else { const float* sp = p.sconv + ((size_t)bs * 2 + t) * DM + ch;
+#pragma unroll
+            for (int e = 0; e < 8; ++e) u0[e] = sp[e]; } }
+    float o[8];
+#pragma unroll
+    for (int e = 0; e < 8; ++e) o[e] = bg[e] * (cw[e] * u0[e] + cw[8 + e] * u1[e] + cw[16 + e] * u2[e]);
+    u32x4 w; w.x = cvt_pk_bf16(o[0], o[1]); w.y = cvt_pk_bf16(o[2], o[3]); w.z = cvt_pk_bf16(o[4], o[5]); w.w = cvt_pk_bf16(o[6], o[7]);
+    *(u32x4*)(AC + (size_t)r * DM + ch) = w;
+    float* so = nullptr;
+    if (prompt) { if (t >= SEQ - 2) so = p.out + O_CONVP + ((size_t)(r >> 11) * 2 + (t - (SEQ - 2))) * DM + ch; }
+    else if (t >= 2) so = p.out + O_CONVS + ((size_t)bs * 2 + (t - 2)) * DM + ch;
+    if (so) {
+#pragma unroll
+        for (int e = 0; e < 8; ++e) so[e] = u2[e]; }
+}
 __device__ __forceinline__ void conv_items(const Params& p) {
     const bf16_t* Z = (const bf16_t*)(p.ws + WS_Z); bf16_t* AC = (bf16_t*)(p.ws + WS_AC);
     const int gt = blockIdx.x * 512 + threadIdx.x, NG = gridDim.x * 512;
-    for (int unit = gt; unit < NTOK * 128; unit += NG) {
-        const int r = unit >> 7, ch = (unit & 127) * 8;
-        const u32x4 uw = *(const u32x4*)(Z + (size_t)r * ZC + Z_U + ch), bw = *(const u32x4*)(Z + (size_t)r * ZC + Z_BG + ch);
-        float u0[8], u1[8], u2[8], bg[8];
-        const unsigned uu[4] = {uw.x, uw.y, uw.z, uw.w}, bb[4] = {bw.x, bw.y, bw.z, bw.w};
-#pragma unroll
-        for (int e = 0; e < 4; ++e) { u2[2 * e] = bf_lo(uu[e]); u2[2 * e + 1] = bf_hi(uu[e]); bg[2 * e] = bf_lo(bb[e]); bg[2 * e + 1] = bf_hi(bb[e]); }
-        const bool prompt = r < NPROMPT; const int t = prompt ? (r & 2047) : ((r - NPROMPT) & 3); const int bs = (r - NPROMPT) >> 2;
-        if (t >= 1) { const u32x4 w = *(const u32x4*)(Z + (size_t)(r - 1) * ZC + Z_U + ch); const unsigned q[4] = {w.x, w.y, w.z, w.w};
-#pragma unroll
-            for (int e = 0; e < 4; ++e) { u1[2 * e] = bf_lo(q[e]); u1[2 * e + 1] = bf_hi(q[e]); } }
-        else if (prompt) {
-#pragma unroll
-            for (int e = 0; e < 8; ++e) u1[e] = 0.f; }
-        else { const float* sp = p.sconv + ((size_t)bs * 2 + 1) * DM + ch;
-#pragma unroll
-            for (int e = 0; e < 8; ++e) u1[e] = sp[e]; }
-        if (t >= 2) { const u32x4 w = *(const u32x4*)(Z + (size_t)(r - 2) * ZC + Z_U + ch); const unsigned q[4] = {w.x, w.y, w.z, w.w};
-#pragma unroll
-            for (int e = 0; e < 4; ++e) { u0[2 * e] = bf_lo(q[e]); u0[2 * e + 1] = bf_hi(q[e]); } }
-        else if (prompt) {
-#pragma unroll
-            for (int e = 0; e < 8; ++e) u0[e] = 0.f; }
-        else { const float* sp = p.sconv + ((size_t)bs * 2 + t) * DM + ch;
-#pragma unroll
-            for (int e = 0; e < 8; ++e) u0[e] = sp[e]; }
-        float o[8];
-#pragma unroll
-        for (int e = 0; e < 8; ++e) o[e] = bg[e] * (p.conv_w[ch + e] * u0[e] + p.conv_w[DM + ch + e] * u1[e] + p.conv_w[2 * DM + ch + e] * u2[e]);
-        u32x4 w; w.x = cvt_pk_bf16(o[0], o[1]); w.y = cvt_pk_bf16(o[2], o[3]); w.z = cvt_pk_bf16(o[4], o[5]); w.w = cvt_pk_bf16(o[6], o[7]);
-        *(u32x4*)(AC + (size_t)r * DM + ch) = w;
-        float* so = nullptr;
-        if (prompt) { if (t >= SEQ - 2) so = p.out + O_CONVP + ((size_t)(r >> 11) * 2 + (t - (SEQ - 2))) * DM + ch; }
-        else if (t >= 2) so = p.out + O_CONVS + ((size_t)bs * 2 + (t - 2)) * DM + ch;
-        if (so) {
-#pragma unroll
-            for (int e = 0; e < 8; ++e) so[e] = u2[e]; }
+    const int ch = (gt & 127) * 8, r0 = gt >> 7, rstep = NG >> 7;
+    float cw[24];
+#pragma unroll
+    for (int e = 0; e < 8; ++e) { cw[e] = p.conv_w[ch + e]; cw[8 + e] = p.conv_w[DM + ch + e]; cw[16 + e] = p.conv_w[2 * DM + ch + e]; }
+    for (int rb = r0; rb < NTOK; rb += 4 * rstep) {
+        u32x4 uw[4], bw[4], w1[4], w2[4];
+#pragma unroll
+        for (int j = 0; j < 4; ++j) { const int r = rb + j * rstep; if (r < NTOK) { const int r1 = r >= 1 ? r - 1 : r, r2 = r >= 2 ? r - 2 : r;
+            uw[j] = *(const u32x4*)(Z + (size_t)r * ZC + Z_U + ch); bw[j] = *(const u32x4*)(Z + (size_t)r * ZC + Z_BG + ch);
+            w1[j] = *(const u32x4*)(Z + (size_t)r1 * ZC + Z_U + ch); w2[j] = *(const u32x4*)(Z + (size_t)r2 * ZC + Z_U + ch); } }
+#pragma unroll
+        for (int j = 0; j < 4; ++j) { const int r = rb + j * rstep; if (r < NTOK) conv_unit(p, Z, AC, r, ch, cw, uw[j], bw[j], w1[j], w2[j]); }
     }
 }
 
@@ -702,7 +738,7 @@
     if (PH_ON(0)) phase0(p, lds);
     PH_SYNC(0);
     if (PH_ON(1)) { pg8::StaticOrder S; S.init(NTOK, NZ, G, c); pg8::Gemm g{(const bf16_t*)(ws + WS_XB), (const bf16_t*)(ws + WS_WIN), NTOK, NZ, DM};
-        EpiZ E{(bf16_t*)(ws + WS_Z), (bf16_t*)(ws + WS_KT)}; pg8::gemm_phase(lds, g, S, E); }
+        EpiZ E{(bf16_t*)(ws + WS_Z), (bf16_t*)(ws + WS_QKV), (bf16_t*)(ws + WS_KT)}; pg8::gemm_phase(lds, g, S, E); }
     PH_SYNC(1);
     if (PH_ON(2)) {
         for (int it = c; it < 256; it += G) { const int xcd = it & 7, idx = it >> 3; mlstm_prompt_item(p, lds, xcd * 4 + (idx >> 3), idx & 7); }
@@ -729,6 +765,10 @@
         EpiResB E{(float*)(ws + WS_R), (const bf16_t*)(ws + WS_H)}; pg8::gemm_phase(lds, g, S, E); }
     PH_SYNC(8);
     if (PH_ON(9)) ln_rows<true>((const float*)(ws + WS_R), p.ln2g, p.ln2b, p.out + O_Y);
+#if MK_MULTI
+    if (p.ph_lo == 11) { for (int it = c; it < 512; it += G) mlstm_sample_item(p, lds, it); }
+    if (p.ph_lo == 12) conv_items(p);
+#endif
 }
 
 extern "C" void kernel_launch(void* const* d_in, const int* in_sizes, int n_in, void* d_out, int out_size, void* d_ws, size_t ws_size, hipStream_t stream) {
@@ -749,6 +789,9 @@
     p.out = (float*)d_out; p.ws = (unsigned char*)d_ws;
 #if MK_MULTI
     for (int ph = 0; ph < 10; ++ph) for (int rep = 0; rep < ((REPMASK >> ph) & 1) + 1; ++rep) { p.ph_lo = ph; p.ph_hi = ph + 1; hipLaunchKernelGGL(mega, dim3(grid), dim3(512), LDS_BYTES, stream, p); }
+#ifdef EXTRA_PH
+    { p.ph_lo = EXTRA_PH; p.ph_hi = EXTRA_PH + 1; hipLaunchKernelGGL(mega, dim3(grid), dim3(512), LDS_BYTES, stream, p); }
+#endif
 #else
     p.ph_lo = 0; p.ph_hi = 10;
     if (hipMemsetAsync((char*)d_ws + WS_BAR, 0, 16384, stream) != hipSuccess) { fprintf(stderr, "memset failed\n"); return; }
```
